# Kernel optimization log

Measured on AMD Instinct MI355X. Metric: run time of the kernel, lower is better.

The kernel has to match this reference:

```python
"""Hybrid bidirectional encoder trunk: DEPTH post-norm (DeepNorm) layers.

Each layer:
  x <- LN1(alpha*x + 0.5*SwiGLU_1(x))                  (macaron half-step FFN)
  x <- LN2(alpha*x + W_o [DiffAttn(x) ; SWA_sink(x)])   (parallel head groups)
  x <- LN3(alpha*x + 0.5*SwiGLU_2(x))                  (macaron half-step FFN)
The mixer uses ONE combined input projection whose columns are split into the
differential-attention head group and the windowed GQA (with sink logits) head
group; both groups use rotary positions; outputs are concatenated over head
groups and passed through ONE output projection.

Inputs: x (BATCH, SEQ, D_MODEL) float32, positions (BATCH, SEQ) int32, weights.
Output: (BATCH, SEQ, D_MODEL).
"""
import math
import jax, jax.numpy as jnp
from jax import lax

D_MODEL = 1024
BATCH = 16
SEQ = 4096
DEPTH = 4

HEAD_DIM = 64
MIX_WIDTH = D_MODEL
DIFF_WIDTH = MIX_WIDTH // 2
DIFF_HEADS = DIFF_WIDTH // (2 * HEAD_DIM)
SWA_WIDTH = MIX_WIDTH - DIFF_WIDTH
SWA_Q_HEADS = SWA_WIDTH // HEAD_DIM
SWA_KV_HEADS = 2
SWA_GROUP = SWA_Q_HEADS // SWA_KV_HEADS
WINDOW = 128
BLOCK = 128
D_FF = ((8 * D_MODEL // 3 + 127) // 128) * 128
ROPE_THETA = 10000.0
ALPHA = (2.0 * DEPTH) ** 0.25
BETA = (8.0 * DEPTH) ** -0.25
LN_EPS = 1e-5
RMS_EPS = 1e-5

DQ = DIFF_HEADS * 2 * HEAD_DIM
DK = DIFF_HEADS * 2 * HEAD_DIM
DV = DIFF_HEADS * 2 * HEAD_DIM
SQ = SWA_Q_HEADS * HEAD_DIM
SK = SWA_KV_HEADS * HEAD_DIM
SV = SWA_KV_HEADS * HEAD_DIM
IN_COLS = DQ + DK + DV + SQ + SK + SV


def layer_norm(x, g, b):
    xf = x.astype(jnp.float32)
    mu = jnp.mean(xf, axis=-1, keepdims=True)
    var = jnp.mean(jnp.square(xf - mu), axis=-1, keepdims=True)
    y = (xf - mu) * lax.rsqrt(var + LN_EPS) * g.astype(jnp.float32) + b.astype(jnp.float32)
    return y.astype(x.dtype)


def swiglu(x, w_in, w_out):
    h = x @ w_in
    gate, up = h[..., :D_FF], h[..., D_FF:]
    return (jax.nn.silu(gate) * up) @ w_out


def rope_tables(positions):
    inv = jnp.power(ROPE_THETA, -jnp.arange(0, HEAD_DIM, 2, dtype=jnp.float32) / HEAD_DIM)
    ang = positions.astype(jnp.float32)[..., None] * inv
    ang = jnp.concatenate([ang, ang], axis=-1)[:, :, None, :]
    return jnp.cos(ang), jnp.sin(ang)


def apply_rope(t, cos, sin):
    half = HEAD_DIM // 2
    t1, t2 = t[..., :half], t[..., half:]
    rot = jnp.concatenate([-t2, t1], axis=-1)
    return (t * cos.astype(t.dtype) + rot * sin.astype(t.dtype)).astype(t.dtype)


def diff_attention(q, k, v, lam, subln_g, lambda_init):
    """Bidirectional differential attention, swept over 128-query blocks.
    q, k: (B,S,H,2,Dh) (rotary applied); v: (B,S,H,2Dh); lam: scalar."""
    B, S = q.shape[0], q.shape[1]
    nb = S // BLOCK
    scale = HEAD_DIM ** -0.5
    qb = q.reshape(B, nb, BLOCK, DIFF_HEADS, 2, HEAD_DIM).transpose(1, 0, 2, 3, 4, 5)

    def one_block(q_blk):
        s = jnp.einsum('bqhcd,bkhcd->bhcqk', q_blk, k).astype(jnp.float32) * scale
        p = jax.nn.softmax(s, axis=-1)
        a = p[:, :, 0] - lam * p[:, :, 1]
        return jnp.einsum('bhqk,bkhe->bqhe', a.astype(v.dtype), v)

    o = lax.map(one_block, qb)
    o = o.transpose(1, 0, 2, 3, 4).reshape(B, S, DIFF_HEADS, 2 * HEAD_DIM)
    of = o.astype(jnp.float32)
    of = of * lax.rsqrt(jnp.mean(jnp.square(of), axis=-1, keepdims=True) + RMS_EPS)
    of = of * subln_g.astype(jnp.float32) * (1.0 - lambda_init)
    return of.astype(v.dtype).reshape(B, S, DIFF_WIDTH)


def band_mask(S):
    nb = S // BLOCK
    qpos = jnp.arange(nb)[:, None, None] * BLOCK + jnp.arange(BLOCK)[None, :, None]
    kpos = (jnp.arange(nb)[:, None, None] - 1) * BLOCK + jnp.arange(3 * BLOCK)[None, None, :]
    return (jnp.abs(qpos - kpos) <= WINDOW) & (kpos >= 0) & (kpos < S)


def swa_sink_attention(q, k, v, sink, mask):
    """Centred sliding-window GQA (|i-j| <= WINDOW) with a per-head sink logit,
    computed in banded blocks. q: (B,S,Hq,Dh); k, v: (B,S,Hkv,Dh); sink: (Hq,)."""
    B, S = q.shape[0], q.shape[1]
    nb = S // BLOCK
    scale = HEAD_DIM ** -0.5
    qb = q.reshape(B, nb, BLOCK, SWA_KV_HEADS, SWA_GROUP, HEAD_DIM)

    def band(t):
        tp = jnp.pad(t, ((0, 0), (BLOCK, BLOCK), (0, 0), (0, 0)))
        tp = tp.reshape(B, nb + 2, BLOCK, SWA_KV_HEADS, HEAD_DIM)
        return jnp.concatenate([tp[:, :-2], tp[:, 1:-1], tp[:, 2:]], axis=2)

    kb, vb = band(k), band(v)
    s = jnp.einsum('bnqhgd,bnkhd->bnhgqk', qb, kb).astype(jnp.float32) * scale
    s = jnp.where(mask[None, :, None, None, :, :], s, -jnp.inf)
    sk = sink.astype(jnp.float32).reshape(1, 1, SWA_KV_HEADS, SWA_GROUP, 1, 1)
    m = jnp.maximum(jnp.max(s, axis=-1, keepdims=True), sk)
    e = jnp.exp(s - m)
    p = e / (jnp.sum(e, axis=-1, keepdims=True) + jnp.exp(sk - m))
    o = jnp.einsum('bnhgqk,bnkhd->bnqhgd', p.astype(v.dtype), vb)
    return o.reshape(B, S, SWA_WIDTH)


def hybrid_mixer(x, cos, sin, mask, w_in, w_out, lam_vec, subln_g, sink, lambda_init):
    B, S = x.shape[0], x.shape[1]
    h = x @ w_in
    o0 = 0
    dq = h[..., o0:o0 + DQ]; o0 += DQ
    dk = h[..., o0:o0 + DK]; o0 += DK
    dv = h[..., o0:o0 + DV]; o0 += DV
    sq = h[..., o0:o0 + SQ]; o0 += SQ
    sk = h[..., o0:o0 + SK]; o0 += SK
    sv = h[..., o0:o0 + SV]

    dq = apply_rope(dq.reshape(B, S, 2 * DIFF_HEADS, HEAD_DIM), cos, sin)
    dk = apply_rope(dk.reshape(B, S, 2 * DIFF_HEADS, HEAD_DIM), cos, sin)
    dq = dq.reshape(B, S, DIFF_HEADS, 2, HEAD_DIM)
    dk = dk.reshape(B, S, DIFF_HEADS, 2, HEAD_DIM)
    dv = dv.reshape(B, S, DIFF_HEADS, 2 * HEAD_DIM)
    lv = lam_vec.astype(jnp.float32)
    lam = jnp.exp(jnp.sum(lv[0] * lv[1])) - jnp.exp(jnp.sum(lv[2] * lv[3])) + lambda_init
    y_diff = diff_attention(dq, dk, dv, lam, subln_g, lambda_init)

    sq = apply_rope(sq.reshape(B, S, SWA_Q_HEADS, HEAD_DIM), cos, sin)
    sk = apply_rope(sk.reshape(B, S, SWA_KV_HEADS, HEAD_DIM), cos, sin)
    sv = sv.reshape(B, S, SWA_KV_HEADS, HEAD_DIM)
    y_swa = swa_sink_attention(sq, sk, sv, sink, mask)

    return jnp.concatenate([y_diff, y_swa], axis=-1) @ w_out


def setup_inputs(seed: int = 0) -> dict:
    key = jax.random.key(seed)
    ks = jax.random.split(key, 14)
    f32 = jnp.float32
    x = jax.random.normal(ks[0], (BATCH, SEQ, D_MODEL), f32)
    positions = jnp.broadcast_to(jnp.arange(SEQ, dtype=jnp.int32)[None, :], (BATCH, SEQ))
    col_scale = jnp.concatenate([
        jnp.ones((DQ + DK,), f32), jnp.full((DV,), BETA, f32),
        jnp.ones((SQ + SK,), f32), jnp.full((SV,), BETA, f32)])
    w_in = jax.random.normal(ks[1], (DEPTH, D_MODEL, IN_COLS), f32) * (D_MODEL ** -0.5) * col_scale
    w_out = jax.random.normal(ks[2], (DEPTH, MIX_WIDTH, D_MODEL), f32) * (MIX_WIDTH ** -0.5) * BETA
    diff_lambda = jax.random.normal(ks[3], (DEPTH, 4, HEAD_DIM), f32) * 0.1
    diff_subln_g = 1.0 + 0.02 * jax.random.normal(ks[4], (DEPTH, 2 * HEAD_DIM), f32)
    swa_sink = 0.5 * jax.random.normal(ks[5], (DEPTH, SWA_Q_HEADS), f32)
    ffn1_w_in = jax.random.normal(ks[6], (DEPTH, D_MODEL, 2 * D_FF), f32) * (D_MODEL ** -0.5)
    ffn1_w_out = jax.random.normal(ks[7], (DEPTH, D_FF, D_MODEL), f32) * (D_FF ** -0.5) * BETA
    ffn2_w_in = jax.random.normal(ks[8], (DEPTH, D_MODEL, 2 * D_FF), f32) * (D_MODEL ** -0.5)
    ffn2_w_out = jax.random.normal(ks[9], (DEPTH, D_FF, D_MODEL), f32) * (D_FF ** -0.5) * BETA
    ln_g = 1.0 + 0.02 * jax.random.normal(ks[10], (DEPTH, 3, D_MODEL), f32)
    ln_b = 0.02 * jax.random.normal(ks[11], (DEPTH, 3, D_MODEL), f32)
    return {"x": x, "positions": positions, "w_in": w_in, "w_out": w_out,
            "diff_lambda": diff_lambda, "diff_subln_g": diff_subln_g, "swa_sink": swa_sink,
            "ffn1_w_in": ffn1_w_in, "ffn1_w_out": ffn1_w_out,
            "ffn2_w_in": ffn2_w_in, "ffn2_w_out": ffn2_w_out,
            "ln_g": ln_g, "ln_b": ln_b}


def reference(x, positions, w_in, w_out, diff_lambda, diff_subln_g, swa_sink,
              ffn1_w_in, ffn1_w_out, ffn2_w_in, ffn2_w_out, ln_g, ln_b):
    S = x.shape[1]
    cos, sin = rope_tables(positions)
    mask = band_mask(S)
    for l in range(DEPTH):
        lambda_init = 0.8 - 0.6 * math.exp(-0.3 * l)
        x = layer_norm(ALPHA * x + 0.5 * swiglu(x, ffn1_w_in[l], ffn1_w_out[l]), ln_g[l, 0], ln_b[l, 0])
        mix = hybrid_mixer(x, cos, sin, mask, w_in[l], w_out[l], diff_lambda[l],
                           diff_subln_g[l], swa_sink[l], lambda_init)
        x = layer_norm(ALPHA * x + mix, ln_g[l, 1], ln_b[l, 1])
        x = layer_norm(ALPHA * x + 0.5 * swiglu(x, ffn2_w_in[l], ffn2_w_out[l]), ln_g[l, 2], ln_b[l, 2])
    return x
```

## Files before the change

### kernel.hip

```cpp
#include <hip/hip_runtime.h>
#include <hip/hip_cooperative_groups.h>
#include <cstdio>
#include <cstdint>
#include <cmath>
namespace cg = cooperative_groups;
namespace pg8 {
#define PG8_LAS __attribute__((address_space(3)))
typedef unsigned short bf16_t;
typedef short bf16x8 __attribute__((ext_vector_type(8)));
typedef float f32x4 __attribute__((ext_vector_type(4)));
typedef unsigned u32x4 __attribute__((ext_vector_type(4)));
constexpr int BM = 256, BK = 64, HALF = 128, HTB = HALF * BK * 2  , STAGE_BYTES = 8 * HTB, NXCD = 8, WGM = 8;

__host__ __device__ __forceinline__ int lds_byte(int r, int c) { const int st = (r >> 4) * 2 + (c >> 5), rr = r & 15, cc = c & 31, ob = rr * 64 + cc * 2; return st * 1024 + (ob ^ (((ob >> 9) & 1) << 5)); }
__host__ __device__ __forceinline__ void stage_rc(int b, int& R, int& C) { const int st = b / 1024, sb = b % 1024, swz = sb ^ (((sb >> 9) & 1) << 5); R = (st >> 1) * 16 + swz / 64; C = (st & 1) * 32 + (swz % 64) / 2; }
__host__ __device__ __forceinline__ int perm32(int rho) { const int n = rho >> 4, i = rho & 15; return 8 * (i >> 2) + 4 * n + (i & 3); }

struct Unit { int pm, pn; };
struct Gemm { const bf16_t* A; const bf16_t* Bt; int M, N, K; };

struct StaticOrder {
    int nM, nN, nwg, G, c;
    __host__ __device__ void init(int M, int N, int G_, int c_) { nM = M / BM; nN = N / BM; nwg = nM * nN; G = G_; c = c_; }
    __host__ __device__ bool next(int i, Unit& u) const {
        const long L = (long)i * G + c; if (L >= nwg) return false;
        int wgid = (int)L; { const int q = nwg / NXCD, r = nwg % NXCD, xcd = wgid % NXCD, off = wgid / NXCD; wgid = (xcd < r ? xcd * (q + 1) : r * (q + 1) + (xcd - r) * q) + off; }
        const int nig = WGM * nN, gid = wgid / nig, fm = gid * WGM, gsz = (nM - fm) < WGM ? (nM - fm) : WGM;
        u.pm = fm + ((wgid % nig) % gsz); u.pn = (wgid % nig) / gsz; return true;
    }
    __device__ __forceinline__ void a_ready(const Unit&) const {}
    __device__ __forceinline__ void done(const Unit&) const {}
};

typedef float f32x2_t __attribute__((ext_vector_type(2))); typedef __bf16 bf16x2_t __attribute__((ext_vector_type(2)));
__device__ __forceinline__ unsigned cvtpk(float lo, float hi) { f32x2_t v = {lo, hi}; bf16x2_t b = __builtin_convertvector(v, bf16x2_t); return __builtin_bit_cast(unsigned, b); }
__device__ __forceinline__ float silu_f(float g) { return g * __builtin_amdgcn_rcpf(1.0f + __builtin_amdgcn_exp2f(-1.4426950408889634f * g)); }

typedef float f32x2v __attribute__((ext_vector_type(2)));
struct RowLN {
    const float* st; const float* cs; const float* bw;
    __device__ __forceinline__ void row(int r, float& a, float& c) const {
        if (st) { const f32x2v s = *(const f32x2v*)(st + 2 * (size_t)r); const float mu = s.x * (1.0f / 1024.0f), var = s.y * (1.0f / 1024.0f) - mu * mu; a = rsqrtf(var + 1e-5f); c = -a * mu; }
        else { a = 1.0f; c = 0.0f; }
    }
};
struct EpiSwiGLU {
    static constexpr bool PERM = true, AFTER_DRAIN = false;
    bf16_t* H; int ldh; RowLN ln;
    __device__ __forceinline__ void operator()(const f32x4 (&acc)[2][2][4][2], const Unit& u, int wr, int wc, int fr, int fq) const {
        const int row0 = u.pm * BM + wr * 64 + fr, col0 = u.pn * HALF + wc * 32 + 8 * fq, wrow0 = u.pn * BM + wc * 32 + 8 * fq;
        f32x4 cs[2][2], bw[2][2];
#pragma unroll
        for (int bj = 0; bj < 2; ++bj)
#pragma unroll
            for (int n = 0; n < 2; ++n) { const f32x4 z = (f32x4){0.f, 0.f, 0.f, 0.f}; cs[bj][n] = ln.st ? *(const f32x4*)(ln.cs + wrow0 + bj * HALF + 4 * n) : z; bw[bj][n] = ln.st ? *(const f32x4*)(ln.bw + wrow0 + bj * HALF + 4 * n) : z; }
#pragma unroll
        for (int ai = 0; ai < 2; ++ai)
#pragma unroll
            for (int m = 0; m < 4; ++m) {
                const int row = row0 + ai * HALF + m * 16; float a, c; ln.row(row, a, c);
                const f32x4 g0 = acc[ai][0][m][0] * a + cs[0][0] * c + bw[0][0], g1 = acc[ai][0][m][1] * a + cs[0][1] * c + bw[0][1];
                const f32x4 u0 = acc[ai][1][m][0] * a + cs[1][0] * c + bw[1][0], u1 = acc[ai][1][m][1] * a + cs[1][1] * c + bw[1][1];
                u32x4 w;
                w.x = cvtpk(silu_f(g0[0]) * u0[0], silu_f(g0[1]) * u0[1]); w.y = cvtpk(silu_f(g0[2]) * u0[2], silu_f(g0[3]) * u0[3]);
                w.z = cvtpk(silu_f(g1[0]) * u1[0], silu_f(g1[1]) * u1[1]); w.w = cvtpk(silu_f(g1[2]) * u1[2], silu_f(g1[3]) * u1[3]);
                *(u32x4*)(H + (size_t)row * ldh + col0) = w;
                if (m & 1) asm volatile("" ::: "memory");
            }
    }
};
struct EpiRes {
    static constexpr bool PERM = true, AFTER_DRAIN = false;
    const float* yprev; float* yout; bf16_t* yb; const float* st; const float* g; const float* b; float* st_new; float alpha, s;
    __device__ __forceinline__ void operator()(const f32x4 (&acc)[2][2][4][2], const Unit& u, int wr, int wc, int fr, int fq) const {
        const int row0 = u.pm * BM + wr * 64 + fr, col0 = u.pn * BM + wc * 32 + 8 * fq;
        f32x4 gv[2][2], bv[2][2];
#pragma unroll
        for (int bj = 0; bj < 2; ++bj)
#pragma unroll
            for (int n = 0; n < 2; ++n) { gv[bj][n] = st ? *(const f32x4*)(g + col0 + bj * HALF + 4 * n) : (f32x4){1.f, 1.f, 1.f, 1.f}; bv[bj][n] = st ? *(const f32x4*)(b + col0 + bj * HALF + 4 * n) : (f32x4){0.f, 0.f, 0.f, 0.f}; }
#pragma unroll
        for (int ai = 0; ai < 2; ++ai)
#pragma unroll
            for (int m = 0; m < 4; ++m) {
                const int row = row0 + ai * HALF + m * 16; const size_t off = (size_t)row * 1024 + col0;
                float a = 1.0f, mu = 0.0f;
                if (st) { const f32x2v sv = *(const f32x2v*)(st + 2 * (size_t)row); mu = sv.x * (1.0f / 1024.0f); a = rsqrtf(sv.y * (1.0f / 1024.0f) - mu * mu + 1e-5f); }
                float s1 = 0.f, s2 = 0.f;
#pragma unroll
                for (int bj = 0; bj < 2; ++bj) {
                    f32x4 y[2];
#pragma unroll
                    for (int n = 0; n < 2; ++n) { const f32x4 yp = *(const f32x4*)(yprev + off + bj * HALF + 4 * n);
                        const f32x4 x = (yp - mu) * a * gv[bj][n] + bv[bj][n];
                        y[n] = x * alpha + acc[ai][bj][m][n] * s;
                        *(f32x4*)(yout + off + bj * HALF + 4 * n) = y[n];
                        s1 += (y[n][0] + y[n][1]) + (y[n][2] + y[n][3]); s2 += (y[n][0] * y[n][0] + y[n][1] * y[n][1]) + (y[n][2] * y[n][2] + y[n][3] * y[n][3]); }
                    u32x4 w; w.x = cvtpk(y[0][0], y[0][1]); w.y = cvtpk(y[0][2], y[0][3]); w.z = cvtpk(y[1][0], y[1][1]); w.w = cvtpk(y[1][2], y[1][3]);
                    *(u32x4*)(yb + off + bj * HALF) = w;
                }
                s1 += __shfl_xor(s1, 16); s1 += __shfl_xor(s1, 32); s2 += __shfl_xor(s2, 16); s2 += __shfl_xor(s2, 32);
                if (fq == 0) { atomicAdd(st_new + 2 * (size_t)row, s1); atomicAdd(st_new + 2 * (size_t)row + 1, s2); }
                if (m & 1) asm volatile("" ::: "memory");
            }
    }
};
struct EpiQKV {
    static constexpr bool PERM = true, AFTER_DRAIN = false;
    bf16_t* O; const float* rope; float qscale; RowLN ln;
    __device__ __forceinline__ void operator()(const f32x4 (&acc)[2][2][4][2], const Unit& u, int wr, int wc, int fr, int fq) const {
        const int pn = u.pn, row0 = u.pm * BM + wr * 64 + fr, col0 = pn * BM + wc * 32 + 8 * fq, i0 = 16 * (wc & 1) + 4 * fq;
        const bool anyrope = (pn != 4 && pn != 5);
        const float sc = (pn < 2 || pn == 6 || pn == 7) ? qscale : 1.0f;
        f32x4 cs[2][2], bw[2][2];
#pragma unroll
        for (int bj = 0; bj < 2; ++bj)
#pragma unroll
            for (int n = 0; n < 2; ++n) { cs[bj][n] = *(const f32x4*)(ln.cs + col0 + bj * HALF + 4 * n); bw[bj][n] = *(const f32x4*)(ln.bw + col0 + bj * HALF + 4 * n); }
#pragma unroll
        for (int ai = 0; ai < 2; ++ai)
#pragma unroll
            for (int m = 0; m < 4; ++m) {
                const int row = row0 + ai * HALF + m * 16; float a, c; ln.row(row, a, c);
                f32x4 cs4 = (f32x4){1.f, 1.f, 1.f, 1.f}, sn = (f32x4){0.f, 0.f, 0.f, 0.f};
                if (anyrope) { cs4 = *(const f32x4*)(rope + (size_t)row * 64 + i0); sn = *(const f32x4*)(rope + (size_t)row * 64 + 32 + i0); }
#pragma unroll
                for (int bj = 0; bj < 2; ++bj) {
                    const bool rp = anyrope && !(pn == 8 && bj == 1);
                    f32x4 v0 = acc[ai][bj][m][0] * a + cs[bj][0] * c + bw[bj][0], v1 = acc[ai][bj][m][1] * a + cs[bj][1] * c + bw[bj][1];
                    if (rp) {
                        const f32x4 a0 = v0, a1 = v1;
                        v0[0] = a0[0] * cs4[0] - a0[1] * sn[0]; v0[1] = a0[1] * cs4[0] + a0[0] * sn[0];
                        v0[2] = a0[2] * cs4[1] - a0[3] * sn[1]; v0[3] = a0[3] * cs4[1] + a0[2] * sn[1];
                        v1[0] = a1[0] * cs4[2] - a1[1] * sn[2]; v1[1] = a1[1] * cs4[2] + a1[0] * sn[2];
                        v1[2] = a1[2] * cs4[3] - a1[3] * sn[3]; v1[3] = a1[3] * cs4[3] + a1[2] * sn[3];
                    }
                    v0 = v0 * sc; v1 = v1 * sc;
                    u32x4 w; w.x = cvtpk(v0[0], v0[1]); w.y = cvtpk(v0[2], v0[3]); w.z = cvtpk(v1[0], v1[1]); w.w = cvtpk(v1[2], v1[3]);
                    *(u32x4*)(O + (size_t)row * 2304 + col0 + bj * HALF) = w;
                }
            }
    }
};

template <class Epi, class Sched, bool ALIGN_EPI = false, bool SP2 = false>
__device__ __forceinline__ void gemm_phase(PG8_LAS unsigned char* lds, const Gemm g, const Sched& S, const Epi& E) {
    int tid_ = threadIdx.x; asm volatile("" : "+v"(tid_));
    const int tid = tid_, wid = __builtin_amdgcn_readfirstlane(tid >> 6), lane = tid & 63, wr = wid >> 2, wc = wid & 3, fr = lane & 15, fq = lane >> 4;
    const int K = g.K, nt = K / BK;
    unsigned voffA[2], voffB[2];
#pragma unroll
    for (int i = 0; i < 2; ++i) { int R, C; stage_rc(tid * 16 + i * 8192, R, C); const int Rb = Epi::PERM ? ((R & ~31) + perm32(R & 31)) : R;
        voffA[i] = (unsigned)(R * K + C) * 2u; voffB[i] = (unsigned)(Rb * K + C) * 2u; }
    const size_t kstep = (size_t)(BK * 2);
    const size_t hstep = (size_t)HALF * K * 2;
    const size_t tstep = 2 * hstep;
    const unsigned ldsw = (unsigned)wid * 1024u;
    const int aoff = lds_byte(wr * 64 + fr, fq * 8), boff = lds_byte(wc * 32 + fr, fq * 8);
#define PG8_SA(b, h) (((b) * 2 + (h)) * HTB)
#define PG8_SB(b, h) ((4 + (b) * 2 + (h)) * HTB)
#define PG8_STAGE(bufoff, gbase, voff) do { _Pragma("unroll") for (int _i = 0; _i < 2; ++_i) \
        __builtin_amdgcn_global_load_lds((const unsigned*)((const char*)(gbase) + (voff)[_i]), (PG8_LAS unsigned*)(lds + (bufoff) + ldsw + _i * 8192), 16, 0, 0); } while (0)
#define PG8_LDA(dst, b, h) do { _Pragma("unroll") for (int m = 0; m < 4; ++m) _Pragma("unroll") for (int k = 0; k < 2; ++k) dst[m][k] = *(const PG8_LAS bf16x8*)(lds + PG8_SA(b, h) + aoff + m * 2048 + k * 1024); } while (0)
#define PG8_LDB(dst, b, h) do { _Pragma("unroll") for (int n = 0; n < 2; ++n) _Pragma("unroll") for (int k = 0; k < 2; ++k) dst[n][k] = *(const PG8_LAS bf16x8*)(lds + PG8_SB(b, h) + boff + n * 2048 + k * 1024); } while (0)
#define PG8_MMA(ai, bj, At, Bt) do { __builtin_amdgcn_s_setprio(1); _Pragma("unroll") for (int m = 0; m < 4; ++m) _Pragma("unroll") for (int n = 0; n < 2; ++n) _Pragma("unroll") for (int k = 0; k < 2; ++k) \
        acc[ai][bj][m][n] = __builtin_amdgcn_mfma_f32_16x16x32_bf16(Bt[n][k], At[m][k], acc[ai][bj][m][n], 0, 0, 0); __builtin_amdgcn_s_setprio(0); } while (0)
#define PG8_WAIT_V(n) asm volatile("s_waitcnt vmcnt(" #n ")" ::: "memory")
#define PG8_WAIT_L(n) asm volatile("s_waitcnt lgkmcnt(" #n ")" ::: "memory")
#define PG8_BAR __builtin_amdgcn_s_barrier()
#define PG8_SCHED __builtin_amdgcn_sched_barrier(0)
    Unit cur, nxt; int ui = 0;
    if (!S.next(0, cur)) return;
    f32x4 acc[2][2][4][2];
#pragma unroll
    for (int a = 0; a < 2; ++a)
#pragma unroll
        for (int b = 0; b < 2; ++b)
#pragma unroll
            for (int m = 0; m < 4; ++m)
#pragma unroll
                for (int n = 0; n < 2; ++n) acc[a][b][m][n] = (f32x4){0.f, 0.f, 0.f, 0.f};
    bf16x8 At[4][2], B0[2][2], B1[2][2];
    const char* cA = (const char*)g.A + (size_t)cur.pm * tstep; const char* cB = (const char*)g.Bt + (size_t)cur.pn * tstep;
    S.a_ready(cur);
    if constexpr (SP2) {
        PG8_STAGE(PG8_SB(0, 0), cB, voffB); PG8_STAGE(PG8_SB(0, 1), cB + hstep, voffB); PG8_STAGE(PG8_SA(0, 0), cA, voffA); PG8_STAGE(PG8_SA(0, 1), cA + hstep, voffA);
        if (wr == 1) PG8_BAR;
        PG8_WAIT_V(2); PG8_BAR;
        PG8_STAGE(PG8_SB(1, 0), cB + kstep, voffB); PG8_STAGE(PG8_SA(1, 0), cA + kstep, voffA); PG8_STAGE(PG8_SB(1, 1), cB + hstep + kstep, voffB);
        PG8_WAIT_V(6); PG8_BAR;
    } else {
        PG8_STAGE(PG8_SB(0, 0), cB, voffB); PG8_STAGE(PG8_SA(0, 0), cA, voffA); PG8_STAGE(PG8_SB(0, 1), cB + hstep, voffB); PG8_STAGE(PG8_SA(0, 1), cA + hstep, voffA);
        if (wr == 1) PG8_BAR;
        PG8_WAIT_V(4); PG8_BAR;
        PG8_STAGE(PG8_SB(1, 0), cB + kstep, voffB); PG8_STAGE(PG8_SA(1, 0), cA + kstep, voffA); PG8_STAGE(PG8_SB(1, 1), cB + hstep + kstep, voffB);
        PG8_WAIT_V(6); PG8_BAR;
    }
    for (;;) {
        const bool has_next = S.next(ui + 1, nxt);
        const char* nA = has_next ? (const char*)g.A + (size_t)nxt.pm * tstep : cA; const char* nB = has_next ? (const char*)g.Bt + (size_t)nxt.pn * tstep : cB;
        for (int t = 0; t < nt; t += 2) {
            const bool last = (t == nt - 2);
            const char* a1 = cA + (size_t)(t + 1) * kstep;
            const char* a2 = last ? nA : cA + (size_t)(t + 2) * kstep; const char* b2 = last ? nB : cB + (size_t)(t + 2) * kstep;
            const char* a3 = a2 + kstep; const char* b3 = b2 + kstep;
            if (last && has_next) S.a_ready(nxt);
            if constexpr (SP2) {
            PG8_LDB(B0, 0, 0); PG8_LDB(B1, 0, 1); PG8_SCHED; PG8_LDA(At, 0, 0); PG8_STAGE(PG8_SA(1, 1), a1 + hstep, voffA);
            PG8_WAIT_V(8); PG8_WAIT_L(0); PG8_BAR; PG8_MMA(0, 0, At, B0); PG8_MMA(0, 1, At, B1); PG8_BAR; PG8_SCHED;
            PG8_LDA(At, 0, 1); PG8_STAGE(PG8_SB(0, 0), b2, voffB); PG8_STAGE(PG8_SB(0, 1), b2 + hstep, voffB); PG8_STAGE(PG8_SA(0, 0), a2, voffA);
            PG8_WAIT_V(8); PG8_WAIT_L(0); PG8_BAR; PG8_MMA(1, 0, At, B0); PG8_MMA(1, 1, At, B1); PG8_BAR; PG8_SCHED;
            PG8_LDB(B0, 1, 0); PG8_LDB(B1, 1, 1); PG8_SCHED; PG8_LDA(At, 1, 0); PG8_STAGE(PG8_SA(0, 1), a2 + hstep, voffA);
            PG8_WAIT_V(8); PG8_WAIT_L(0); PG8_BAR; PG8_MMA(0, 0, At, B0); PG8_MMA(0, 1, At, B1); PG8_BAR; PG8_SCHED;
            PG8_LDA(At, 1, 1); PG8_STAGE(PG8_SB(1, 0), b3, voffB); PG8_STAGE(PG8_SB(1, 1), b3 + hstep, voffB); PG8_STAGE(PG8_SA(1, 0), a3, voffA);
            PG8_WAIT_V(8); PG8_WAIT_L(0); PG8_BAR; PG8_MMA(1, 0, At, B0); PG8_MMA(1, 1, At, B1); PG8_BAR; PG8_SCHED;
            } else {
            PG8_LDB(B0, 0, 0); PG8_SCHED; PG8_LDA(At, 0, 0); PG8_STAGE(PG8_SA(1, 1), a1 + hstep, voffA);
            PG8_WAIT_L(8); PG8_BAR; PG8_WAIT_L(0); PG8_MMA(0, 0, At, B0); PG8_BAR; PG8_SCHED;
            PG8_LDB(B1, 0, 1); PG8_STAGE(PG8_SB(0, 0), b2, voffB);
            PG8_BAR; PG8_WAIT_L(0); PG8_MMA(0, 1, At, B1); PG8_BAR;
            PG8_LDA(At, 0, 1); PG8_STAGE(PG8_SA(0, 0), a2, voffA);
            PG8_BAR; PG8_WAIT_L(0); PG8_MMA(1, 0, At, B0); PG8_BAR; PG8_SCHED;
            PG8_STAGE(PG8_SB(0, 1), b2 + hstep, voffB);
            PG8_WAIT_V(6); PG8_BAR; PG8_MMA(1, 1, At, B1); PG8_BAR;
            PG8_LDB(B0, 1, 0); PG8_SCHED; PG8_LDA(At, 1, 0); PG8_STAGE(PG8_SA(0, 1), a2 + hstep, voffA);
            PG8_WAIT_L(8); PG8_BAR; PG8_WAIT_L(0); PG8_MMA(0, 0, At, B0); PG8_BAR; PG8_SCHED;
            PG8_LDB(B1, 1, 1); PG8_STAGE(PG8_SB(1, 0), b3, voffB);
            PG8_BAR; PG8_WAIT_L(0); PG8_MMA(0, 1, At, B1); PG8_BAR;
            PG8_LDA(At, 1, 1); PG8_STAGE(PG8_SA(1, 0), a3, voffA);
            PG8_BAR; PG8_WAIT_L(0); PG8_MMA(1, 0, At, B0); PG8_BAR; PG8_SCHED;
            PG8_STAGE(PG8_SB(1, 1), b3 + hstep, voffB);
            PG8_WAIT_V(6); PG8_BAR; PG8_MMA(1, 1, At, B1); PG8_BAR;
            }
        }
        if constexpr (ALIGN_EPI) { if (wr == 0) PG8_BAR; }
        if constexpr (!Epi::AFTER_DRAIN) { E(acc, cur, wr, wc, fr, fq); S.done(cur); }
        if (!has_next) break;
#pragma unroll
        for (int a = 0; a < 2; ++a)
#pragma unroll
            for (int b = 0; b < 2; ++b)
#pragma unroll
                for (int m = 0; m < 4; ++m)
#pragma unroll
                    for (int n = 0; n < 2; ++n) acc[a][b][m][n] = (f32x4){0.f, 0.f, 0.f, 0.f};
        cur = nxt; cA = nA; cB = nB; ++ui;
        if constexpr (ALIGN_EPI) { if (wr == 1) PG8_BAR; }
    }
    PG8_WAIT_V(0);
    if constexpr (!ALIGN_EPI) { if (wr == 0) PG8_BAR; }
    PG8_BAR;
    if constexpr (Epi::AFTER_DRAIN) { E.fused(acc, cur, wr, wc, fr, fq, lds, wid, lane); S.done(cur); }
#undef PG8_SA
#undef PG8_SB
#undef PG8_STAGE
#undef PG8_LDA
#undef PG8_LDB
#undef PG8_MMA
#undef PG8_WAIT_V
#undef PG8_WAIT_L
#undef PG8_BAR
#undef PG8_SCHED
}
}

namespace att {
using pg8::bf16_t; using pg8::bf16x8; using pg8::f32x4; using pg8::u32x4; using pg8::cvtpk;
#define ALDS __attribute__((address_space(3)))
typedef float f32x16 __attribute__((ext_vector_type(16)));
typedef short s16x4 __attribute__((ext_vector_type(4)));
typedef unsigned u32x2 __attribute__((ext_vector_type(2)));
constexpr int PITCH = 2304;
constexpr float THR = 8.0f;
__device__ __forceinline__ void glds16(const void* gsrc, unsigned lds_dst) { unsigned keep;
    asm volatile("s_mov_b32 %0, m0\n\ts_mov_b32 m0, %2\n\ts_nop 0\n\tglobal_load_lds_dwordx4 %1, off\n\ts_mov_b32 m0, %0" : "=&s"(keep) : "v"(gsrc), "s"(lds_dst) : "memory"); }
__device__ __forceinline__ unsigned rfl(unsigned v) { return (unsigned)__builtin_amdgcn_readfirstlane((int)v); }
__device__ __forceinline__ int pi23(int x) { return (x & ~12) | ((x & 4) << 1) | ((x & 8) >> 1); }
__device__ __forceinline__ s16x4 vtr(const ALDS unsigned char* p) { return __builtin_bit_cast(s16x4, __builtin_amdgcn_ds_read_tr16_b64_v4i16((ALDS s16x4*)p)); }
__device__ __forceinline__ float halfswap_max(float v) { auto rr = __builtin_amdgcn_permlane32_swap(__float_as_uint(v), __float_as_uint(v), false, false); return fmaxf(__uint_as_float(rr[0]), __uint_as_float(rr[1])); }
__device__ __forceinline__ float halfswap_sum(float v) { auto rr = __builtin_amdgcn_permlane32_swap(__float_as_uint(v), __float_as_uint(v), false, false); return __uint_as_float(rr[0]) + __uint_as_float(rr[1]); }

template <int DV, bool BAND>
__device__ __forceinline__ float attn_core(ALDS unsigned char* ring, const int wid, const int lane,
                                           const bf16_t* Qw, const bf16_t* ksrc, const bf16_t* vsrc, const int koff,
                                           const int t0, const int t1, const int tq, const int qpos, const float m_init, float l, f32x16 (&o)[DV / 32]) {
    constexpr int NDB = DV / 32, SLOT = (DV == 128) ? 32768 : 16384, VOFF = (DV == 128) ? 16384 : 8192, ROWB = DV * 2, NP = (DV == 128) ? 4 : 2;
    const int r32 = lane & 31, hi = lane >> 5;
    const unsigned ring_a = (unsigned)(uintptr_t)ring;
    bf16x8 qr[4];
#pragma unroll
    for (int d0 = 0; d0 < 4; ++d0) qr[d0] = *(const bf16x8*)(Qw + (size_t)r32 * PITCH + d0 * 16 + hi * 8);
#define ATT_ISSUE(t_, so_) do { const size_t go_ = (size_t)(t_) * (64 * PITCH); const unsigned d_ = ring_a + (unsigned)(so_) + (unsigned)wid * 1024u; \
        glds16(ksrc + go_, rfl(d_)); \
        if (DV == 128) { glds16(ksrc + go_ + 64, rfl(d_ + 8192u)); glds16(vsrc + go_, rfl(ring_a + (unsigned)(so_) + (unsigned)VOFF + (unsigned)wid * 2048u)); \
                         glds16(vsrc + go_ + 4 * PITCH, rfl(ring_a + (unsigned)(so_) + (unsigned)VOFF + (unsigned)wid * 2048u + 1024u)); } \
        else { glds16(vsrc + go_, rfl(d_ + (unsigned)VOFF)); } } while (0)
    ATT_ISSUE(t0, 0);
    { const int tn = (t0 + 1 < t1) ? t0 + 1 : t1 - 1; ATT_ISSUE(tn, SLOT); }
    const int g = (lane >> 4) & 1, q4 = (lane & 15) >> 2, p = lane & 3, sw = (DV == 128) ? q4 : (q4 >> 1);
    int va[NDB];
#pragma unroll
    for (int db = 0; db < NDB; ++db) va[db] = VOFF + (8 * hi + q4) * ROWB + ((db ^ sw) << 6) + (2 * g + (p >> 1)) * 16 + 8 * (p & 1);
    const int ka = koff + hi * 1024 + r32 * 16;
    float m = m_init;
    f32x16 negm;
#pragma unroll
    for (int r = 0; r < 16; ++r) negm[r] = -m;
#pragma unroll
    for (int db = 0; db < NDB; ++db)
#pragma unroll
        for (int r = 0; r < 16; ++r) o[db][r] = 0.f;
    int s_cur = 0, s_n2 = 2 * SLOT;
    for (int t = t0; t < t1; ++t) {
        asm volatile("s_waitcnt vmcnt(%0)" :: "n"(NP) : "memory");
        asm volatile("s_waitcnt lgkmcnt(0)\n\ts_barrier" ::: "memory");
        { const int tn = (t + 2 < t1) ? t + 2 : t1 - 1; ATT_ISSUE(tn, s_n2); }
        const ALDS unsigned char* sb = ring + s_cur;
        f32x16 p0 = negm, p1 = negm;
        bf16x8 kf[8];
#pragma unroll
        for (int d0 = 0; d0 < 4; ++d0) { kf[2 * d0] = *(const ALDS bf16x8*)(sb + ka + d0 * 2048); kf[2 * d0 + 1] = *(const ALDS bf16x8*)(sb + ka + d0 * 2048 + 512); }
        s16x4 vlo[2][4], vhh[2][4];
#pragma unroll
        for (int ks = 0; ks < 4; ++ks) { vlo[0][ks] = vtr(sb + va[0] + ks * (16 * ROWB)); vhh[0][ks] = vtr(sb + va[0] + ks * (16 * ROWB) + 4 * ROWB); }
        __builtin_amdgcn_sched_barrier(0);
#pragma unroll
        for (int d0 = 0; d0 < 4; ++d0) {
            p0 = __builtin_amdgcn_mfma_f32_32x32x16_bf16(kf[2 * d0], qr[d0], p0, 0, 0, 0);
            p1 = __builtin_amdgcn_mfma_f32_32x32x16_bf16(kf[2 * d0 + 1], qr[d0], p1, 0, 0, 0);
        }
        if (BAND) {
            if (t == tq - 2 || t == tq + 2) {
                const int rel0 = t * 64 + 8 * hi - qpos;
#pragma unroll
                for (int r = 0; r < 16; ++r) { const int rel = rel0 + 16 * (r >> 3) + (r & 7);
                    if (rel < -128 || rel > 128) p0[r] = -INFINITY;
                    if (rel + 32 < -128 || rel + 32 > 128) p1[r] = -INFINITY; }
            }
        }
        float mx = fmaxf(p0[0], p1[0]);
#pragma unroll
        for (int r = 1; r < 16; ++r) mx = fmaxf(fmaxf(mx, p0[r]), p1[r]);
        mx = halfswap_max(mx);
        const bool first = (!BAND) && (t == t0);
        const float dl = first ? mx : ((mx > THR) ? mx : 0.f);
        if (__any(dl != 0.f)) {
            m += dl;
#pragma unroll
            for (int r = 0; r < 16; ++r) { p0[r] -= dl; p1[r] -= dl; negm[r] = -m; }
            const float f = first ? 1.f : __builtin_amdgcn_exp2f(-dl);
            l *= f;
#pragma unroll
            for (int db = 0; db < NDB; ++db)
#pragma unroll
                for (int r = 0; r < 16; ++r) o[db][r] *= f;
        }
        float s0 = 0.f, s1 = 0.f;
#pragma unroll
        for (int r = 0; r < 16; ++r) { p0[r] = __builtin_amdgcn_exp2f(p0[r]); p1[r] = __builtin_amdgcn_exp2f(p1[r]); s0 += p0[r]; s1 += p1[r]; }
        l += s0 + s1;
        bf16x8 pf[4];
        { u32x4 w;
          w.x = cvtpk(p0[0], p0[1]); w.y = cvtpk(p0[2], p0[3]); w.z = cvtpk(p0[4], p0[5]); w.w = cvtpk(p0[6], p0[7]); pf[0] = __builtin_bit_cast(bf16x8, w);
          w.x = cvtpk(p0[8], p0[9]); w.y = cvtpk(p0[10], p0[11]); w.z = cvtpk(p0[12], p0[13]); w.w = cvtpk(p0[14], p0[15]); pf[1] = __builtin_bit_cast(bf16x8, w);
          w.x = cvtpk(p1[0], p1[1]); w.y = cvtpk(p1[2], p1[3]); w.z = cvtpk(p1[4], p1[5]); w.w = cvtpk(p1[6], p1[7]); pf[2] = __builtin_bit_cast(bf16x8, w);
          w.x = cvtpk(p1[8], p1[9]); w.y = cvtpk(p1[10], p1[11]); w.z = cvtpk(p1[12], p1[13]); w.w = cvtpk(p1[14], p1[15]); pf[3] = __builtin_bit_cast(bf16x8, w); }
#pragma unroll
        for (int db = 0; db < NDB; ++db) {
            if (db + 1 < NDB) {
#pragma unroll
                for (int ks = 0; ks < 4; ++ks) { vlo[(db + 1) & 1][ks] = vtr(sb + va[db + 1] + ks * (16 * ROWB)); vhh[(db + 1) & 1][ks] = vtr(sb + va[db + 1] + ks * (16 * ROWB) + 4 * ROWB); }
            }
            __builtin_amdgcn_sched_barrier(0);
#pragma unroll
            for (int ks = 0; ks < 4; ++ks) {
                const s16x4 lo = vlo[db & 1][ks], hh = vhh[db & 1][ks];
                const bf16x8 vf = (bf16x8){lo[0], lo[1], lo[2], lo[3], hh[0], hh[1], hh[2], hh[3]};
                o[db] = __builtin_amdgcn_mfma_f32_32x32x16_bf16(vf, pf[ks], o[db], 0, 0, 0);
            }
        }
        s_cur = (s_cur == 2 * SLOT) ? 0 : s_cur + SLOT; s_n2 = (s_n2 == 2 * SLOT) ? 0 : s_n2 + SLOT;
    }
    asm volatile("s_waitcnt vmcnt(0) lgkmcnt(0)\n\ts_barrier" ::: "memory");
#undef ATT_ISSUE
    return l;
}

__device__ __forceinline__ void diff_unit(ALDS unsigned char* ring, const int wid, int lane, const bf16_t* qkv, bf16_t* ymix, const int u, const float lam, const float post, const float* subg) {
    asm volatile("" : "+v"(lane));
    const int bh = u >> 5, qb = u & 31, b = bh >> 2, h = bh & 3, comp = wid >> 2, wq = wid & 3, r32 = lane & 31, hi = lane >> 5;
    const size_t rowbase = (size_t)b * 4096;
    const int q0 = qb * 128 + wq * 32;
    const bf16_t* Qw = qkv + (rowbase + q0) * PITCH + h * 128 + comp * 64;
    const bf16_t* ksrc = qkv + (rowbase + pi23(lane)) * PITCH + 512 + h * 128 + wid * 8;
    const bf16_t* vsrc = qkv + (rowbase + 8 * wid + (lane >> 4)) * PITCH + 1024 + h * 128 + (((lane & 15) ^ ((lane >> 4) << 2)) * 8);
    f32x16 o[4];
    float l = attn_core<128, false>(ring, wid, lane, Qw, ksrc, vsrc, comp * 8192, 0, 64, 0, 0, 0.f, 0.f, o);
    l = halfswap_sum(l);
    const float inv = 1.0f / l;
    ALDS f32x4* X = (ALDS f32x4*)ring + (size_t)wq * (16 * 64);
    if (comp == 1) {
#pragma unroll
        for (int db = 0; db < 4; ++db)
#pragma unroll
            for (int rq = 0; rq < 4; ++rq) X[(db * 4 + rq) * 64 + lane] = (f32x4){o[db][4 * rq] * inv, o[db][4 * rq + 1] * inv, o[db][4 * rq + 2] * inv, o[db][4 * rq + 3] * inv};
    }
    asm volatile("s_waitcnt lgkmcnt(0)\n\ts_barrier" ::: "memory");
    if (comp == 0) {
        float ss = 0.f;
#pragma unroll
        for (int db = 0; db < 4; ++db)
#pragma unroll
            for (int rq = 0; rq < 4; ++rq) { const f32x4 o2 = X[(db * 4 + rq) * 64 + lane];
#pragma unroll
                for (int e = 0; e < 4; ++e) { const float d = o[db][4 * rq + e] * inv - lam * o2[e]; o[db][4 * rq + e] = d; ss += d * d; } }
        ss = halfswap_sum(ss);
        const float rs = rsqrtf(ss * (1.0f / 128.0f) + 1e-5f) * post;
        bf16_t* orow = ymix + (rowbase + q0 + r32) * 1024 + h * 128 + 4 * hi;
#pragma unroll
        for (int db = 0; db < 4; ++db)
#pragma unroll
            for (int rq = 0; rq < 4; ++rq) { const f32x4 gv = *(const f32x4*)(subg + 32 * db + 8 * rq + 4 * hi);
                u32x2 w; w.x = cvtpk(o[db][4 * rq] * rs * gv[0], o[db][4 * rq + 1] * rs * gv[1]); w.y = cvtpk(o[db][4 * rq + 2] * rs * gv[2], o[db][4 * rq + 3] * rs * gv[3]);
                *(u32x2*)(orow + 32 * db + 8 * rq) = w; }
    }
    asm volatile("s_waitcnt lgkmcnt(0)\n\ts_barrier" ::: "memory");
}

__device__ __forceinline__ void swa_unit(ALDS unsigned char* ring, const int wid, int lane, const bf16_t* qkv, bf16_t* ymix, const int u, const float* sink) {
    asm volatile("" : "+v"(lane));
    const int bkv = u >> 6, qblk = u & 63, b = bkv >> 1, kvh = bkv & 1, head = kvh * 4 + (wid >> 1), r32 = lane & 31, hi = lane >> 5;
    const size_t rowbase = (size_t)b * 4096;
    const int q0 = qblk * 64 + (wid & 1) * 32;
    const bf16_t* Qw = qkv + (rowbase + q0) * PITCH + 1536 + head * 64;
    const bf16_t* ksrc = qkv + (rowbase + pi23(lane)) * PITCH + 2048 + kvh * 64 + wid * 8;
    const bf16_t* vsrc = qkv + (rowbase + 8 * wid + (lane >> 3)) * PITCH + 2176 + kvh * 64 + (((lane & 7) ^ (((lane >> 4) & 1) << 2)) * 8);
    const int t0 = (qblk - 2 > 0) ? qblk - 2 : 0, t1 = ((qblk + 2 < 63) ? qblk + 2 : 63) + 1;
    f32x16 o[2];
    float l = attn_core<64, true>(ring, wid, lane, Qw, ksrc, vsrc, 0, t0, t1, qblk, q0 + r32, sink[head] * 1.4426950408889634f, (hi == 0) ? 1.0f : 0.0f, o);
    l = halfswap_sum(l);
    const float inv = 1.0f / l;
    bf16_t* orow = ymix + (rowbase + q0 + r32) * 1024 + 512 + head * 64 + 4 * hi;
#pragma unroll
    for (int db = 0; db < 2; ++db)
#pragma unroll
        for (int rq = 0; rq < 4; ++rq) { u32x2 w; w.x = cvtpk(o[db][4 * rq] * inv, o[db][4 * rq + 1] * inv); w.y = cvtpk(o[db][4 * rq + 2] * inv, o[db][4 * rq + 3] * inv);
            *(u32x2*)(orow + 32 * db + 8 * rq) = w; }
}
}

#ifndef REP_ATT
#define REP_ATT 1
#endif
#ifndef REP_G1
#define REP_G1 1
#endif
#ifndef REP_SYNC
#define REP_SYNC 1
#endif
#ifndef REP_LN
#define REP_LN 1
#endif
#ifndef REP_PRO
#define REP_PRO 1
#endif
constexpr int NWAVES = 8;
constexpr int M = 65536, D = 1024, FF = 2816, NIN = 2304, SEQ = 4096, DEPTH = 4;
constexpr size_t MiB = 1u << 20;
constexpr size_t W1_OFF = 0, W1_B = (size_t)2 * FF * D * 2, W2_OFF = W1_OFF + W1_B, W2_B = (size_t)D * FF * 2, WIN_OFF = W2_OFF + W2_B, WIN_B = (size_t)NIN * D * 2,
                 WO_OFF = WIN_OFF + WIN_B, WO_B = (size_t)D * D * 2, W3_OFF = WO_OFF + WO_B, W4_OFF = W3_OFF + W1_B, WL_STRIDE = W4_OFF + W2_B;
constexpr size_t WS_W = 0, WS_ROPE = 160 * MiB, WS_XB = 176 * MiB, WS_H = 304 * MiB, WS_YM = 656 * MiB, WS_CSBW = 784 * MiB, WS_ST = 785 * MiB, WS_END = 786 * MiB;
constexpr int CSBW_N = 2 * FF;
static_assert((size_t)DEPTH * 3 * 2 * CSBW_N * 4 <= MiB && (size_t)2 * M * 2 * 4 <= MiB, "aux map");
static_assert(WL_STRIDE * DEPTH <= WS_ROPE && WS_ROPE + (size_t)M * 64 * 4 <= WS_XB && WS_XB + (size_t)M * D * 2 <= WS_H && WS_H + (size_t)M * FF * 2 <= WS_YM && WS_YM + (size_t)M * D * 2 <= WS_END, "d_ws map");
constexpr int LDS_BYTES = 147456;
constexpr float ALPHA = 1.681792830507429f;
constexpr float QSCALE = 0.125f * 1.4426950408889634f;

typedef unsigned short bf16;
typedef float f32x4 __attribute__((ext_vector_type(4)));
typedef unsigned v4u __attribute__((ext_vector_type(4)));
typedef unsigned v2u __attribute__((ext_vector_type(2)));
using pg8::cvtpk;

struct Args { const float* in[13]; float* out; unsigned char* ws; float inv[32]; float lam_init[4]; };

__device__ __forceinline__ float wave_sum(float v) {
#pragma unroll
    for (int o = 1; o < 64; o <<= 1) v += __shfl_xor(v, o);
    return v;
}
__device__ __forceinline__ int src_col(int type, int n) {
    if (type == 1) { const int pn = n >> 8, w = n & 255; return (w < 128) ? (128 * pn + w) : (FF + 128 * pn + (w - 128)); }
    if (type == 2) { const bool rp = (n < 1024) || (n >= 1536 && n < 2176); return rp ? ((n & ~63) + ((n & 63) >> 1) + 32 * (n & 1)) : n; }
    return n;
}
__device__ __forceinline__ void transpose_item(const float* W, int K, int N, int type, const float* gk, bf16* WT, ALDS float* scr, int item, int lane) {
    const int nblk = N / 32, kb = item / nblk, nb = item % nblk, k0 = 64 * kb, n0 = 32 * nb;
    const int sc = src_col(type, n0 + (lane & 31));
#pragma unroll 8
    for (int i = 0; i < 32; ++i) { const int kk = 2 * i + (lane >> 5); scr[kk * 33 + (lane & 31)] = W[(size_t)(k0 + kk) * N + sc] * (gk ? gk[k0 + kk] : 1.0f); }
    asm volatile("s_waitcnt lgkmcnt(0)" ::: "memory");
    const int c = lane & 7;
#pragma unroll
    for (int j = 0; j < 4; ++j) { const int n = (lane >> 3) + 8 * j; const ALDS float* s = scr + (8 * c) * 33 + n;
        v4u o; o.x = cvtpk(s[0 * 33], s[1 * 33]); o.y = cvtpk(s[2 * 33], s[3 * 33]); o.z = cvtpk(s[4 * 33], s[5 * 33]); o.w = cvtpk(s[6 * 33], s[7 * 33]);
        *(v4u*)(WT + (size_t)(n0 + n) * K + k0 + 8 * c) = o; }
    asm volatile("s_waitcnt lgkmcnt(0)" ::: "memory");
}
__device__ __forceinline__ void sincos_f32angle(float ang, float& c, float& s) {
    const double a = (double)ang, k = __builtin_rint(a * 0.63661977236758134308);
    double r = __builtin_fma(-k, 1.57079632679489655800e+00, a); r = __builtin_fma(-k, 6.12323399573676603587e-17, r);
    const double r2 = r * r;
    double sp = -1.0 / 1307674368000.0; sp = sp * r2 + 1.0 / 6227020800.0; sp = sp * r2 - 1.0 / 39916800.0; sp = sp * r2 + 1.0 / 362880.0; sp = sp * r2 - 1.0 / 5040.0; sp = sp * r2 + 1.0 / 120.0; sp = sp * r2 - 1.0 / 6.0;
    const double sn = r + r * r2 * sp;
    double cp = 1.0 / 20922789888000.0; cp = cp * r2 - 1.0 / 87178291200.0; cp = cp * r2 + 1.0 / 479001600.0; cp = cp * r2 - 1.0 / 3628800.0; cp = cp * r2 + 1.0 / 40320.0; cp = cp * r2 - 1.0 / 720.0; cp = cp * r2 + 1.0 / 24.0; cp = cp * r2 - 0.5;
    const double cn = 1.0 + r2 * cp;
    const int q = ((int)k) & 3;
    const double cc = (q == 0) ? cn : (q == 1) ? -sn : (q == 2) ? -cn : sn;
    const double ss = (q == 0) ? sn : (q == 1) ? cn : (q == 2) ? -sn : -cn;
    c = (float)cc; s = (float)ss;
}
__device__ __forceinline__ void ln_row(const float* xrow, const float* g, const float* bta, float* orow, bf16* brow, int lane) {
    asm volatile("" : "+v"(lane));
    const f32x4* xr = (const f32x4*)xrow + lane;
    f32x4 v[4]; float s = 0.f;
#pragma unroll
    for (int j = 0; j < 4; ++j) { v[j] = xr[64 * j]; s += (v[j][0] + v[j][1]) + (v[j][2] + v[j][3]); }
    const float mean = wave_sum(s) * (1.f / D); float s2 = 0.f;
#pragma unroll
    for (int j = 0; j < 4; ++j) { v[j] = v[j] - mean; s2 += (v[j][0] * v[j][0] + v[j][1] * v[j][1]) + (v[j][2] * v[j][2] + v[j][3] * v[j][3]); }
    const float rstd = 1.0f / sqrtf(wave_sum(s2) * (1.f / D) + 1e-5f);
#pragma unroll
    for (int j = 0; j < 4; ++j) { const f32x4 gg = *((const f32x4*)g + lane + 64 * j), bb = *((const f32x4*)bta + lane + 64 * j);
        const f32x4 y = v[j] * rstd * gg + bb;
        *((f32x4*)orow + lane + 64 * j) = y;
        v2u w; w.x = cvtpk(y[0], y[1]); w.y = cvtpk(y[2], y[3]); *((v2u*)brow + lane + 64 * j) = w; }
}

__global__ void __launch_bounds__(NWAVES * 64, 2) fwd_megakernel(Args args) {
    extern __shared__ __attribute__((aligned(16))) unsigned char lds_raw[];
    cg::grid_group grid = cg::this_grid();
#define GSYNC() do { for (int rs_ = 0; rs_ < REP_SYNC; ++rs_) grid.sync(); } while (0)
    ALDS unsigned char* lds = (ALDS unsigned char*)lds_raw;
    const int tid = threadIdx.x, lane = tid & 63, wave = __builtin_amdgcn_readfirstlane(tid >> 6);
    const int G = gridDim.x, bx = blockIdx.x, vcu = (G % 8 == 0) ? (bx % 8) * (G / 8) + bx / 8 : bx;
    unsigned char* ws = args.ws;
    const float* x_in = args.in[0]; const int* positions = (const int*)args.in[1];
    float* out = args.out;
    bf16* XB = (bf16*)(ws + WS_XB); bf16* HB = (bf16*)(ws + WS_H); bf16* QKV = (bf16*)(ws + WS_H); bf16* YM = (bf16*)(ws + WS_YM);
    float* ROPE = (float*)(ws + WS_ROPE); float* CSBW = (float*)(ws + WS_CSBW); float* ST = (float*)(ws + WS_ST);
    const int gw = vcu * NWAVES + wave, NGW = G * NWAVES;

    for (int rep = 0; rep < REP_PRO; ++rep) {
        ALDS float* scr = (ALDS float*)(lds + wave * 16384);
        constexpr int I1 = (D / 64) * (2 * FF / 32), I2 = (FF / 64) * (D / 32), I3 = (D / 64) * (NIN / 32), I4 = (D / 64) * (D / 32), IL = 2 * I1 + 2 * I2 + I3 + I4;
        for (int it = gw; it < IL * DEPTH; it += NGW) {
            const int l = it / IL; int r = it % IL;
            unsigned char* wl = ws + WS_W + (size_t)l * WL_STRIDE;
            if (r < I1) { transpose_item(args.in[7] + (size_t)l * D * 2 * FF, D, 2 * FF, 1, (l > 0) ? args.in[11] + (size_t)((l - 1) * 3 + 2) * D : nullptr, (bf16*)(wl + W1_OFF), scr, r, lane); continue; } r -= I1;
            if (r < I2) { transpose_item(args.in[8] + (size_t)l * FF * D, FF, D, 0, nullptr, (bf16*)(wl + W2_OFF), scr, r, lane); continue; } r -= I2;
            if (r < I3) { transpose_item(args.in[2] + (size_t)l * D * NIN, D, NIN, 2, args.in[11] + (size_t)(l * 3) * D, (bf16*)(wl + WIN_OFF), scr, r, lane); continue; } r -= I3;
            if (r < I4) { transpose_item(args.in[3] + (size_t)l * D * D, D, D, 0, nullptr, (bf16*)(wl + WO_OFF), scr, r, lane); continue; } r -= I4;
            if (r < I1) { transpose_item(args.in[9] + (size_t)l * D * 2 * FF, D, 2 * FF, 1, args.in[11] + (size_t)(l * 3 + 1) * D, (bf16*)(wl + W3_OFF), scr, r, lane); continue; } r -= I1;
            transpose_item(args.in[10] + (size_t)l * FF * D, FF, D, 0, nullptr, (bf16*)(wl + W4_OFF), scr, r, lane);
        }
        const size_t gt = (size_t)vcu * (NWAVES * 64) + tid, GT = (size_t)G * NWAVES * 64;
        for (size_t i = gt; i < (size_t)M * D / 4; i += GT) { const f32x4 v = *((const f32x4*)x_in + i); v2u w; w.x = cvtpk(v[0], v[1]); w.y = cvtpk(v[2], v[3]); *((v2u*)XB + i) = w; }
        for (size_t i = gt; i < (size_t)M * 32; i += GT) { const int row = (int)(i >> 5), k = (int)(i & 31); float c, s; sincos_f32angle((float)positions[row] * args.inv[k], c, s);
            ROPE[(size_t)row * 64 + k] = c; ROPE[(size_t)row * 64 + 32 + k] = s; }
        for (size_t i = gt; i < (size_t)M * 2; i += GT) ST[i] = 0.f;
        {
            ALDS float* red = (ALDS float*)(lds + 131072);
            constexpr int CG0 = 2 * FF / 64, CG1 = NIN / 64, CGL = 2 * CG0 + CG1;
            for (int cgi = vcu; cgi < CGL * DEPTH; cgi += G) {
                const int l = cgi / CGL; int r = cgi % CGL; int j = 0;
                if (r >= CG0) { r -= CG0; j = 1; if (r >= CG1) { r -= CG1; j = 2; } }
                const int lnidx = (j == 0) ? (l - 1) * 3 + 2 : (j == 1) ? l * 3 : l * 3 + 1;
                if (lnidx < 0) continue;
                const int N = (j == 1) ? NIN : 2 * FF, type = (j == 1) ? 2 : 1;
                const float* W = (j == 0) ? args.in[7] + (size_t)l * D * 2 * FF : (j == 1) ? args.in[2] + (size_t)l * D * NIN : args.in[9] + (size_t)l * D * 2 * FF;
                const float* gk = args.in[11] + (size_t)lnidx * D; const float* bk = args.in[12] + (size_t)lnidx * D;
                const int n = r * 64 + lane, sc = src_col(type, n);
                float c1 = 0.f, b1 = 0.f;
#pragma unroll 16
                for (int k = wave * 128; k < wave * 128 + 128; ++k) { const float w = W[(size_t)k * N + sc]; const float gw = gk[k] * w;
                    c1 += __uint_as_float(cvtpk(gw, 0.f) << 16); b1 += bk[k] * w; }
                red[(wave * 64 + lane) * 2] = c1; red[(wave * 64 + lane) * 2 + 1] = b1;
                __syncthreads();
                if (wave == 0) { float cc = 0.f, bb = 0.f;
#pragma unroll
                    for (int w8 = 0; w8 < 8; ++w8) { cc += red[(w8 * 64 + lane) * 2]; bb += red[(w8 * 64 + lane) * 2 + 1]; }
                    float* dst = CSBW + (size_t)((l * 3 + j) * 2) * CSBW_N; dst[n] = cc; dst[CSBW_N + n] = bb; }
                __syncthreads();
            }
        }
    }
    GSYNC();

#define ZERO_ST(buf_) do { int t_ = tid; asm volatile("" : "+v"(t_)); float* z_ = ST + (size_t)(buf_) * M * 2; for (int i_ = vcu * (NWAVES * 64) + t_; i_ < M * 2; i_ += G * NWAVES * 64) z_[i_] = 0.f; } while (0)
    for (int l = 0; l < DEPTH; ++l) {
        unsigned char* wl = ws + WS_W + (size_t)l * WL_STRIDE;
        const float* lng = args.in[11]; const float* lnb = args.in[12];
        { const int k = 3 * l; ZERO_ST(k & 1);
          const float* cb = CSBW + (size_t)((l * 3 + 0) * 2) * CSBW_N;
          pg8::Gemm g{XB, (const bf16*)(wl + W1_OFF), M, 2 * FF, D}; pg8::StaticOrder S; S.init(M, 2 * FF, G, bx);
          pg8::EpiSwiGLU E{HB, FF, pg8::RowLN{(k == 0) ? nullptr : ST + (size_t)((k - 1) & 1) * M * 2, cb, cb + CSBW_N}};
          for (int rep = 0; rep < REP_G1; ++rep) pg8::gemm_phase<pg8::EpiSwiGLU, pg8::StaticOrder, true, true>(lds, g, S, E); }
        GSYNC();
        { const int k = 3 * l;
          pg8::Gemm g{HB, (const bf16*)(wl + W2_OFF), M, D, FF}; pg8::StaticOrder S; S.init(M, D, G, bx);
          pg8::EpiRes E{(k == 0) ? x_in : (const float*)out, out, XB, (k == 0) ? nullptr : ST + (size_t)((k - 1) & 1) * M * 2, lng + (size_t)(k > 0 ? k - 1 : 0) * D, lnb + (size_t)(k > 0 ? k - 1 : 0) * D, ST + (size_t)(k & 1) * M * 2, ALPHA, 0.5f};
          pg8::gemm_phase<pg8::EpiRes, pg8::StaticOrder, true, true>(lds, g, S, E); }
        GSYNC();
        { const int k = 3 * l + 1; ZERO_ST(k & 1);
          const float* cb = CSBW + (size_t)((l * 3 + 1) * 2) * CSBW_N;
          pg8::Gemm g{XB, (const bf16*)(wl + WIN_OFF), M, NIN, D}; pg8::StaticOrder S; S.init(M, NIN, G, bx);
          pg8::EpiQKV E{QKV, ROPE, QSCALE, pg8::RowLN{ST + (size_t)((k - 1) & 1) * M * 2, cb, cb + CSBW_N}};
          pg8::gemm_phase<pg8::EpiQKV, pg8::StaticOrder, true, true>(lds, g, S, E); }
        GSYNC();
        {
            const float* lv = args.in[4] + (size_t)l * 256;
            int la = lane; asm volatile("" : "+v"(la));
            const float a1 = wave_sum(lv[la] * lv[64 + la]), a2 = wave_sum(lv[128 + la] * lv[192 + la]);
            const float lam_init = args.lam_init[l], lam = expf(a1) - expf(a2) + lam_init;
            const float* subg = args.in[5] + (size_t)l * 128; const float* sink = args.in[6] + (size_t)l * 8;
            for (int rep = 0; rep < REP_ATT; ++rep) {
            for (int u = vcu; u < 2048; u += G) att::diff_unit(lds, wave, lane, QKV, YM, u, lam, 1.0f - lam_init, subg);
            for (int u = vcu; u < 2048; u += G) att::swa_unit(lds, wave, lane, QKV, YM, u, sink);
            }
        }
        GSYNC();
        { const int k = 3 * l + 1;
          pg8::Gemm g{YM, (const bf16*)(wl + WO_OFF), M, D, D}; pg8::StaticOrder S; S.init(M, D, G, bx);
          pg8::EpiRes E{out, out, XB, ST + (size_t)((k - 1) & 1) * M * 2, lng + (size_t)(k - 1) * D, lnb + (size_t)(k - 1) * D, ST + (size_t)(k & 1) * M * 2, ALPHA, 1.0f};
          pg8::gemm_phase<pg8::EpiRes, pg8::StaticOrder, true, true>(lds, g, S, E); }
        GSYNC();
        { const int k = 3 * l + 2; ZERO_ST(k & 1);
          const float* cb = CSBW + (size_t)((l * 3 + 2) * 2) * CSBW_N;
          pg8::Gemm g{XB, (const bf16*)(wl + W3_OFF), M, 2 * FF, D}; pg8::StaticOrder S; S.init(M, 2 * FF, G, bx);
          pg8::EpiSwiGLU E{HB, FF, pg8::RowLN{ST + (size_t)((k - 1) & 1) * M * 2, cb, cb + CSBW_N}};
          for (int rep = 0; rep < REP_G1; ++rep) pg8::gemm_phase<pg8::EpiSwiGLU, pg8::StaticOrder, true, true>(lds, g, S, E); }
        GSYNC();
        { const int k = 3 * l + 2;
          pg8::Gemm g{HB, (const bf16*)(wl + W4_OFF), M, D, FF}; pg8::StaticOrder S; S.init(M, D, G, bx);
          pg8::EpiRes E{out, out, XB, ST + (size_t)((k - 1) & 1) * M * 2, lng + (size_t)(k - 1) * D, lnb + (size_t)(k - 1) * D, ST + (size_t)(k & 1) * M * 2, ALPHA, 0.5f};
          pg8::gemm_phase<pg8::EpiRes, pg8::StaticOrder, true, true>(lds, g, S, E); }
        GSYNC();
    }
    for (int m = gw; m < M; m += NGW) ln_row(out + (size_t)m * D, args.in[11] + (size_t)11 * D, args.in[12] + (size_t)11 * D, out + (size_t)m * D, XB + (size_t)m * D, lane);
}

extern "C" void kernel_launch(void* const* d_in, const int* in_sizes, int n_in, void* d_out, int out_size, void* d_ws, size_t ws_size, hipStream_t stream) {
    static int grid = 0;
    if (grid == 0) {
        if (n_in != 13 || in_sizes[0] != M * D || out_size != M * D || ws_size < WS_END) { fprintf(stderr, "kernel_launch: unexpected shapes (n_in %d, in0 %d, out %d, ws %zu); nothing launched\n", n_in, n_in > 0 ? in_sizes[0] : -1, out_size, ws_size); grid = -1; return; }
        int dev = 0, cus = 0, per_cu = 0;
        if (hipGetDevice(&dev) != hipSuccess || hipDeviceGetAttribute(&cus, hipDeviceAttributeMultiprocessorCount, dev) != hipSuccess) { grid = -1; return; }
        if (hipFuncSetAttribute((const void*)fwd_megakernel, hipFuncAttributeMaxDynamicSharedMemorySize, LDS_BYTES) != hipSuccess) { fprintf(stderr, "kernel_launch: hipFuncSetAttribute failed\n"); grid = -1; return; }
        if (hipOccupancyMaxActiveBlocksPerMultiprocessor(&per_cu, (const void*)fwd_megakernel, NWAVES * 64, LDS_BYTES) != hipSuccess || per_cu < 1) { fprintf(stderr, "kernel_launch: occupancy query gives %d\n", per_cu); per_cu = 1; }
        (void)hipGetLastError();
        grid = cus * 1;
    }
    if (grid < 0) return;
    Args a{};
    for (int i = 0; i < 13; ++i) a.in[i] = (const float*)d_in[i];
    a.out = (float*)d_out; a.ws = (unsigned char*)d_ws;
    for (int i = 0; i < 32; ++i) a.inv[i] = (float)pow(10000.0, -(double)(2 * i) / 64.0);
    for (int l = 0; l < 4; ++l) a.lam_init[l] = (float)(0.8 - 0.6 * exp(-0.3 * (double)l));
    void* kargs[] = {&a};
    const hipError_t e = hipLaunchCooperativeKernel((const void*)fwd_megakernel, dim3(grid), dim3(NWAVES * 64), kargs, LDS_BYTES, stream);
    if (e != hipSuccess) fprintf(stderr, "kernel_launch: cooperative launch failed: %s (grid %d)\n", hipGetErrorString(e), grid);
}
```

Baseline: 16.69 ms.

## Store residual stream in fp16 only, use f16 MFMA for LN-folded GEMMs, pipeline attention PV

The fp32 residual copy in the output buffer is dropped. The residual stream now lives only as an fp16 activation that is read back and un-normalised in each residual epilogue, and the final LayerNorm reads that fp16 row. GEMMs whose activations are this fp16 stream (FFN-in and QKV) switch to f16 MFMA with f16-converted weights, so that the bf16 dual copy is no longer needed. The attention PV loop is reordered so the exp/convert for the next 8-wide P slice overlaps the MFMAs of the current slice, with explicit sched_group_barriers. Together these cut fp32 read/write traffic per residual epilogue, at the risk of fp16 range and precision loss on a residual that grows by alpha each layer.

```diff
diff --git a/kernel.hip b/kernel.hip
--- a/kernel.hip
+++ b/kernel.hip
@@ -34,6 +34,12 @@
 
 typedef float f32x2_t __attribute__((ext_vector_type(2))); typedef __bf16 bf16x2_t __attribute__((ext_vector_type(2)));
 __device__ __forceinline__ unsigned cvtpk(float lo, float hi) { f32x2_t v = {lo, hi}; bf16x2_t b = __builtin_convertvector(v, bf16x2_t); return __builtin_bit_cast(unsigned, b); }
+typedef _Float16 f16x8 __attribute__((ext_vector_type(8))); typedef _Float16 f16x2_t __attribute__((ext_vector_type(2)));
+template <bool F16> __device__ __forceinline__ f32x4 mma16(bf16x8 a, bf16x8 b, f32x4 c) {
+    if constexpr (F16) return __builtin_amdgcn_mfma_f32_16x16x32_f16(__builtin_bit_cast(f16x8, a), __builtin_bit_cast(f16x8, b), c, 0, 0, 0);
+    else return __builtin_amdgcn_mfma_f32_16x16x32_bf16(a, b, c, 0, 0, 0);
+}
+__device__ __forceinline__ unsigned cvtpk_h(float lo, float hi) { f16x2_t v = {(_Float16)lo, (_Float16)hi}; return __builtin_bit_cast(unsigned, v); }
 __device__ __forceinline__ float silu_f(float g) { return g * __builtin_amdgcn_rcpf(1.0f + __builtin_amdgcn_exp2f(-1.4426950408889634f * g)); }
 
 typedef float f32x2v __attribute__((ext_vector_type(2)));
@@ -45,7 +51,7 @@
     }
 };
 struct EpiSwiGLU {
-    static constexpr bool PERM = true, AFTER_DRAIN = false;
+    static constexpr bool PERM = true, AFTER_DRAIN = false, F16 = true;
     bf16_t* H; int ldh; RowLN ln;
     __device__ __forceinline__ void operator()(const f32x4 (&acc)[2][2][4][2], const Unit& u, int wr, int wc, int fr, int fq) const {
         const int row0 = u.pm * BM + wr * 64 + fr, col0 = u.pn * HALF + wc * 32 + 8 * fq, wrow0 = u.pn * BM + wc * 32 + 8 * fq;
@@ -70,8 +76,8 @@
     }
 };
 struct EpiRes {
-    static constexpr bool PERM = true, AFTER_DRAIN = false;
-    const float* yprev; float* yout; bf16_t* yb; const float* st; const float* g; const float* b; float* st_new; float alpha, s;
+    static constexpr bool PERM = true, AFTER_DRAIN = false, F16 = false;
+    const float* x0; bf16_t* yh; const float* st; const float* g; const float* b; float* st_new; float alpha, s;
     __device__ __forceinline__ void operator()(const f32x4 (&acc)[2][2][4][2], const Unit& u, int wr, int wc, int fr, int fq) const {
         const int row0 = u.pm * BM + wr * 64 + fr, col0 = u.pn * BM + wc * 32 + 8 * fq;
         f32x4 gv[2][2], bv[2][2];
@@ -89,15 +95,17 @@
                 float s1 = 0.f, s2 = 0.f;
 #pragma unroll
                 for (int bj = 0; bj < 2; ++bj) {
+                    f32x4 yp[2];
+                    if (st) { const f16x8 hv = *(const f16x8*)(yh + off + bj * HALF);
+                        yp[0] = (f32x4){(float)hv[0], (float)hv[1], (float)hv[2], (float)hv[3]}; yp[1] = (f32x4){(float)hv[4], (float)hv[5], (float)hv[6], (float)hv[7]}; }
+                    else { yp[0] = *(const f32x4*)(x0 + off + bj * HALF); yp[1] = *(const f32x4*)(x0 + off + bj * HALF + 4); }
                     f32x4 y[2];
 #pragma unroll
-                    for (int n = 0; n < 2; ++n) { const f32x4 yp = *(const f32x4*)(yprev + off + bj * HALF + 4 * n);
-                        const f32x4 x = (yp - mu) * a * gv[bj][n] + bv[bj][n];
+                    for (int n = 0; n < 2; ++n) { const f32x4 x = (yp[n] - mu) * a * gv[bj][n] + bv[bj][n];
                         y[n] = x * alpha + acc[ai][bj][m][n] * s;
-                        *(f32x4*)(yout + off + bj * HALF + 4 * n) = y[n];
                         s1 += (y[n][0] + y[n][1]) + (y[n][2] + y[n][3]); s2 += (y[n][0] * y[n][0] + y[n][1] * y[n][1]) + (y[n][2] * y[n][2] + y[n][3] * y[n][3]); }
-                    u32x4 w; w.x = cvtpk(y[0][0], y[0][1]); w.y = cvtpk(y[0][2], y[0][3]); w.z = cvtpk(y[1][0], y[1][1]); w.w = cvtpk(y[1][2], y[1][3]);
-                    *(u32x4*)(yb + off + bj * HALF) = w;
+                    u32x4 w; w.x = cvtpk_h(y[0][0], y[0][1]); w.y = cvtpk_h(y[0][2], y[0][3]); w.z = cvtpk_h(y[1][0], y[1][1]); w.w = cvtpk_h(y[1][2], y[1][3]);
+                    *(u32x4*)(yh + off + bj * HALF) = w;
                 }
                 s1 += __shfl_xor(s1, 16); s1 += __shfl_xor(s1, 32); s2 += __shfl_xor(s2, 16); s2 += __shfl_xor(s2, 32);
                 if (fq == 0) { atomicAdd(st_new + 2 * (size_t)row, s1); atomicAdd(st_new + 2 * (size_t)row + 1, s2); }
@@ -106,7 +114,7 @@
     }
 };
 struct EpiQKV {
-    static constexpr bool PERM = true, AFTER_DRAIN = false;
+    static constexpr bool PERM = true, AFTER_DRAIN = false, F16 = true;
     bf16_t* O; const float* rope; float qscale; RowLN ln;
     __device__ __forceinline__ void operator()(const f32x4 (&acc)[2][2][4][2], const Unit& u, int wr, int wc, int fr, int fq) const {
         const int pn = u.pn, row0 = u.pm * BM + wr * 64 + fr, col0 = pn * BM + wc * 32 + 8 * fq, i0 = 16 * (wc & 1) + 4 * fq;
@@ -164,7 +172,7 @@
 #define PG8_LDA(dst, b, h) do { _Pragma("unroll") for (int m = 0; m < 4; ++m) _Pragma("unroll") for (int k = 0; k < 2; ++k) dst[m][k] = *(const PG8_LAS bf16x8*)(lds + PG8_SA(b, h) + aoff + m * 2048 + k * 1024); } while (0)
 #define PG8_LDB(dst, b, h) do { _Pragma("unroll") for (int n = 0; n < 2; ++n) _Pragma("unroll") for (int k = 0; k < 2; ++k) dst[n][k] = *(const PG8_LAS bf16x8*)(lds + PG8_SB(b, h) + boff + n * 2048 + k * 1024); } while (0)
 #define PG8_MMA(ai, bj, At, Bt) do { __builtin_amdgcn_s_setprio(1); _Pragma("unroll") for (int m = 0; m < 4; ++m) _Pragma("unroll") for (int n = 0; n < 2; ++n) _Pragma("unroll") for (int k = 0; k < 2; ++k) \
-        acc[ai][bj][m][n] = __builtin_amdgcn_mfma_f32_16x16x32_bf16(Bt[n][k], At[m][k], acc[ai][bj][m][n], 0, 0, 0); __builtin_amdgcn_s_setprio(0); } while (0)
+        acc[ai][bj][m][n] = mma16<Epi::F16>(Bt[n][k], At[m][k], acc[ai][bj][m][n]); __builtin_amdgcn_s_setprio(0); } while (0)
 #define PG8_WAIT_V(n) asm volatile("s_waitcnt vmcnt(" #n ")" ::: "memory")
 #define PG8_WAIT_L(n) asm volatile("s_waitcnt lgkmcnt(" #n ")" ::: "memory")
 #define PG8_BAR __builtin_amdgcn_s_barrier()
@@ -320,9 +328,9 @@
         bf16x8 kf[8];
 #pragma unroll
         for (int d0 = 0; d0 < 4; ++d0) { kf[2 * d0] = *(const ALDS bf16x8*)(sb + ka + d0 * 2048); kf[2 * d0 + 1] = *(const ALDS bf16x8*)(sb + ka + d0 * 2048 + 512); }
-        s16x4 vlo[2][4], vhh[2][4];
-#pragma unroll
-        for (int ks = 0; ks < 4; ++ks) { vlo[0][ks] = vtr(sb + va[0] + ks * (16 * ROWB)); vhh[0][ks] = vtr(sb + va[0] + ks * (16 * ROWB) + 4 * ROWB); }
+        s16x4 vlo[2][NDB], vhh[2][NDB];
+#pragma unroll
+        for (int db = 0; db < NDB; ++db) { vlo[0][db] = vtr(sb + va[db]); vhh[0][db] = vtr(sb + va[db] + 4 * ROWB); }
         __builtin_amdgcn_sched_barrier(0);
 #pragma unroll
         for (int d0 = 0; d0 < 4; ++d0) {
@@ -355,30 +363,41 @@
 #pragma unroll
                 for (int r = 0; r < 16; ++r) o[db][r] *= f;
         }
-        float s0 = 0.f, s1 = 0.f;
-#pragma unroll
-        for (int r = 0; r < 16; ++r) { p0[r] = __builtin_amdgcn_exp2f(p0[r]); p1[r] = __builtin_amdgcn_exp2f(p1[r]); s0 += p0[r]; s1 += p1[r]; }
-        l += s0 + s1;
-        bf16x8 pf[4];
-        { u32x4 w;
-          w.x = cvtpk(p0[0], p0[1]); w.y = cvtpk(p0[2], p0[3]); w.z = cvtpk(p0[4], p0[5]); w.w = cvtpk(p0[6], p0[7]); pf[0] = __builtin_bit_cast(bf16x8, w);
-          w.x = cvtpk(p0[8], p0[9]); w.y = cvtpk(p0[10], p0[11]); w.z = cvtpk(p0[12], p0[13]); w.w = cvtpk(p0[14], p0[15]); pf[1] = __builtin_bit_cast(bf16x8, w);
-          w.x = cvtpk(p1[0], p1[1]); w.y = cvtpk(p1[2], p1[3]); w.z = cvtpk(p1[4], p1[5]); w.w = cvtpk(p1[6], p1[7]); pf[2] = __builtin_bit_cast(bf16x8, w);
-          w.x = cvtpk(p1[8], p1[9]); w.y = cvtpk(p1[10], p1[11]); w.z = cvtpk(p1[12], p1[13]); w.w = cvtpk(p1[14], p1[15]); pf[3] = __builtin_bit_cast(bf16x8, w); }
-#pragma unroll
-        for (int db = 0; db < NDB; ++db) {
-            if (db + 1 < NDB) {
-#pragma unroll
-                for (int ks = 0; ks < 4; ++ks) { vlo[(db + 1) & 1][ks] = vtr(sb + va[db + 1] + ks * (16 * ROWB)); vhh[(db + 1) & 1][ks] = vtr(sb + va[db + 1] + ks * (16 * ROWB) + 4 * ROWB); }
+        float ssum = 0.f;
+        bf16x8 pf;
+#define ATT_EXP_SLICE(P_, B_, DST_) do { u32x4 w_; \
+        P_[B_ + 0] = __builtin_amdgcn_exp2f(P_[B_ + 0]); P_[B_ + 1] = __builtin_amdgcn_exp2f(P_[B_ + 1]); P_[B_ + 2] = __builtin_amdgcn_exp2f(P_[B_ + 2]); P_[B_ + 3] = __builtin_amdgcn_exp2f(P_[B_ + 3]); \
+        P_[B_ + 4] = __builtin_amdgcn_exp2f(P_[B_ + 4]); P_[B_ + 5] = __builtin_amdgcn_exp2f(P_[B_ + 5]); P_[B_ + 6] = __builtin_amdgcn_exp2f(P_[B_ + 6]); P_[B_ + 7] = __builtin_amdgcn_exp2f(P_[B_ + 7]); \
+        ssum += ((P_[B_ + 0] + P_[B_ + 1]) + (P_[B_ + 2] + P_[B_ + 3])) + ((P_[B_ + 4] + P_[B_ + 5]) + (P_[B_ + 6] + P_[B_ + 7])); \
+        w_.x = cvtpk(P_[B_ + 0], P_[B_ + 1]); w_.y = cvtpk(P_[B_ + 2], P_[B_ + 3]); w_.z = cvtpk(P_[B_ + 4], P_[B_ + 5]); w_.w = cvtpk(P_[B_ + 6], P_[B_ + 7]); DST_ = __builtin_bit_cast(bf16x8, w_); } while (0)
+        ATT_EXP_SLICE(p0, 0, pf);
+        __builtin_amdgcn_sched_barrier(0);
+#pragma unroll
+        for (int ks = 0; ks < 4; ++ks) {
+            bf16x8 pfn = pf;
+            if (ks + 1 < 4) {
+#pragma unroll
+                for (int db = 0; db < NDB; ++db) { vlo[(ks + 1) & 1][db] = vtr(sb + va[db] + (ks + 1) * (16 * ROWB)); vhh[(ks + 1) & 1][db] = vtr(sb + va[db] + (ks + 1) * (16 * ROWB) + 4 * ROWB); }
+            }
+#pragma unroll
+            for (int db = 0; db < NDB; ++db) {
+                const s16x4 lo = vlo[ks & 1][db], hh = vhh[ks & 1][db];
+                const bf16x8 vf = (bf16x8){lo[0], lo[1], lo[2], lo[3], hh[0], hh[1], hh[2], hh[3]};
+                o[db] = __builtin_amdgcn_mfma_f32_32x32x16_bf16(vf, pf, o[db], 0, 0, 0);
+            }
+            if (ks == 0) ATT_EXP_SLICE(p0, 8, pfn);
+            if (ks == 1) ATT_EXP_SLICE(p1, 0, pfn);
+            if (ks == 2) ATT_EXP_SLICE(p1, 8, pfn);
+            if (ks + 1 < 4) {
+                __builtin_amdgcn_sched_group_barrier(0x100, 2 * NDB, 0);
+#pragma unroll
+                for (int db = 0; db < NDB; ++db) { __builtin_amdgcn_sched_group_barrier(0x008, 1, 0); __builtin_amdgcn_sched_group_barrier(0x002, 20 / NDB, 0); }
             }
             __builtin_amdgcn_sched_barrier(0);
-#pragma unroll
-            for (int ks = 0; ks < 4; ++ks) {
-                const s16x4 lo = vlo[db & 1][ks], hh = vhh[db & 1][ks];
-                const bf16x8 vf = (bf16x8){lo[0], lo[1], lo[2], lo[3], hh[0], hh[1], hh[2], hh[3]};
-                o[db] = __builtin_amdgcn_mfma_f32_32x32x16_bf16(vf, pf[ks], o[db], 0, 0, 0);
-            }
+            pf = pfn;
         }
+#undef ATT_EXP_SLICE
+        l += ssum;
         s_cur = (s_cur == 2 * SLOT) ? 0 : s_cur + SLOT; s_n2 = (s_n2 == 2 * SLOT) ? 0 : s_n2 + SLOT;
     }
     asm volatile("s_waitcnt vmcnt(0) lgkmcnt(0)\n\ts_barrier" ::: "memory");
@@ -495,7 +514,7 @@
     if (type == 2) { const bool rp = (n < 1024) || (n >= 1536 && n < 2176); return rp ? ((n & ~63) + ((n & 63) >> 1) + 32 * (n & 1)) : n; }
     return n;
 }
-__device__ __forceinline__ void transpose_item(const float* W, int K, int N, int type, const float* gk, bf16* WT, ALDS float* scr, int item, int lane) {
+template <bool F16> __device__ __forceinline__ void transpose_item(const float* W, int K, int N, int type, const float* gk, bf16* WT, ALDS float* scr, int item, int lane) {
     const int nblk = N / 32, kb = item / nblk, nb = item % nblk, k0 = 64 * kb, n0 = 32 * nb;
     const int sc = src_col(type, n0 + (lane & 31));
 #pragma unroll 8
@@ -504,7 +523,8 @@
     const int c = lane & 7;
 #pragma unroll
     for (int j = 0; j < 4; ++j) { const int n = (lane >> 3) + 8 * j; const ALDS float* s = scr + (8 * c) * 33 + n;
-        v4u o; o.x = cvtpk(s[0 * 33], s[1 * 33]); o.y = cvtpk(s[2 * 33], s[3 * 33]); o.z = cvtpk(s[4 * 33], s[5 * 33]); o.w = cvtpk(s[6 * 33], s[7 * 33]);
+        v4u o; if (F16) { o.x = pg8::cvtpk_h(s[0 * 33], s[1 * 33]); o.y = pg8::cvtpk_h(s[2 * 33], s[3 * 33]); o.z = pg8::cvtpk_h(s[4 * 33], s[5 * 33]); o.w = pg8::cvtpk_h(s[6 * 33], s[7 * 33]); }
+        else { o.x = cvtpk(s[0 * 33], s[1 * 33]); o.y = cvtpk(s[2 * 33], s[3 * 33]); o.z = cvtpk(s[4 * 33], s[5 * 33]); o.w = cvtpk(s[6 * 33], s[7 * 33]); }
         *(v4u*)(WT + (size_t)(n0 + n) * K + k0 + 8 * c) = o; }
     asm volatile("s_waitcnt lgkmcnt(0)" ::: "memory");
 }
@@ -536,6 +556,21 @@
         const f32x4 y = v[j] * rstd * gg + bb;
         *((f32x4*)orow + lane + 64 * j) = y;
         v2u w; w.x = cvtpk(y[0], y[1]); w.y = cvtpk(y[2], y[3]); *((v2u*)brow + lane + 64 * j) = w; }
+}
+
+__device__ __forceinline__ void ln_row_h(const bf16* hrow, const float* g, const float* bta, float* orow, int lane) {
+    asm volatile("" : "+v"(lane));
+    typedef _Float16 h4 __attribute__((ext_vector_type(4)));
+    f32x4 v[4]; float s = 0.f;
+#pragma unroll
+    for (int j = 0; j < 4; ++j) { const h4 h = *((const h4*)hrow + lane + 64 * j); v[j] = (f32x4){(float)h[0], (float)h[1], (float)h[2], (float)h[3]}; s += (v[j][0] + v[j][1]) + (v[j][2] + v[j][3]); }
+    const float mean = wave_sum(s) * (1.f / D); float s2 = 0.f;
+#pragma unroll
+    for (int j = 0; j < 4; ++j) { v[j] = v[j] - mean; s2 += (v[j][0] * v[j][0] + v[j][1] * v[j][1]) + (v[j][2] * v[j][2] + v[j][3] * v[j][3]); }
+    const float rstd = 1.0f / sqrtf(wave_sum(s2) * (1.f / D) + 1e-5f);
+#pragma unroll
+    for (int j = 0; j < 4; ++j) { const f32x4 gg = *((const f32x4*)g + lane + 64 * j), bb = *((const f32x4*)bta + lane + 64 * j);
+        *((f32x4*)orow + lane + 64 * j) = v[j] * rstd * gg + bb; }
 }
 
 __global__ void __launch_bounds__(NWAVES * 64, 2) fwd_megakernel(Args args) {
@@ -558,15 +593,15 @@
         for (int it = gw; it < IL * DEPTH; it += NGW) {
             const int l = it / IL; int r = it % IL;
             unsigned char* wl = ws + WS_W + (size_t)l * WL_STRIDE;
-            if (r < I1) { transpose_item(args.in[7] + (size_t)l * D * 2 * FF, D, 2 * FF, 1, (l > 0) ? args.in[11] + (size_t)((l - 1) * 3 + 2) * D : nullptr, (bf16*)(wl + W1_OFF), scr, r, lane); continue; } r -= I1;
-            if (r < I2) { transpose_item(args.in[8] + (size_t)l * FF * D, FF, D, 0, nullptr, (bf16*)(wl + W2_OFF), scr, r, lane); continue; } r -= I2;
-            if (r < I3) { transpose_item(args.in[2] + (size_t)l * D * NIN, D, NIN, 2, args.in[11] + (size_t)(l * 3) * D, (bf16*)(wl + WIN_OFF), scr, r, lane); continue; } r -= I3;
-            if (r < I4) { transpose_item(args.in[3] + (size_t)l * D * D, D, D, 0, nullptr, (bf16*)(wl + WO_OFF), scr, r, lane); continue; } r -= I4;
-            if (r < I1) { transpose_item(args.in[9] + (size_t)l * D * 2 * FF, D, 2 * FF, 1, args.in[11] + (size_t)(l * 3 + 1) * D, (bf16*)(wl + W3_OFF), scr, r, lane); continue; } r -= I1;
-            transpose_item(args.in[10] + (size_t)l * FF * D, FF, D, 0, nullptr, (bf16*)(wl + W4_OFF), scr, r, lane);
+            if (r < I1) { transpose_item<true>(args.in[7] + (size_t)l * D * 2 * FF, D, 2 * FF, 1, (l > 0) ? args.in[11] + (size_t)((l - 1) * 3 + 2) * D : nullptr, (bf16*)(wl + W1_OFF), scr, r, lane); continue; } r -= I1;
+            if (r < I2) { transpose_item<false>(args.in[8] + (size_t)l * FF * D, FF, D, 0, nullptr, (bf16*)(wl + W2_OFF), scr, r, lane); continue; } r -= I2;
+            if (r < I3) { transpose_item<true>(args.in[2] + (size_t)l * D * NIN, D, NIN, 2, args.in[11] + (size_t)(l * 3) * D, (bf16*)(wl + WIN_OFF), scr, r, lane); continue; } r -= I3;
+            if (r < I4) { transpose_item<false>(args.in[3] + (size_t)l * D * D, D, D, 0, nullptr, (bf16*)(wl + WO_OFF), scr, r, lane); continue; } r -= I4;
+            if (r < I1) { transpose_item<true>(args.in[9] + (size_t)l * D * 2 * FF, D, 2 * FF, 1, args.in[11] + (size_t)(l * 3 + 1) * D, (bf16*)(wl + W3_OFF), scr, r, lane); continue; } r -= I1;
+            transpose_item<false>(args.in[10] + (size_t)l * FF * D, FF, D, 0, nullptr, (bf16*)(wl + W4_OFF), scr, r, lane);
         }
         const size_t gt = (size_t)vcu * (NWAVES * 64) + tid, GT = (size_t)G * NWAVES * 64;
-        for (size_t i = gt; i < (size_t)M * D / 4; i += GT) { const f32x4 v = *((const f32x4*)x_in + i); v2u w; w.x = cvtpk(v[0], v[1]); w.y = cvtpk(v[2], v[3]); *((v2u*)XB + i) = w; }
+        for (size_t i = gt; i < (size_t)M * D / 4; i += GT) { const f32x4 v = *((const f32x4*)x_in + i); v2u w; w.x = pg8::cvtpk_h(v[0], v[1]); w.y = pg8::cvtpk_h(v[2], v[3]); *((v2u*)XB + i) = w; }
         for (size_t i = gt; i < (size_t)M * 32; i += GT) { const int row = (int)(i >> 5), k = (int)(i & 31); float c, s; sincos_f32angle((float)positions[row] * args.inv[k], c, s);
             ROPE[(size_t)row * 64 + k] = c; ROPE[(size_t)row * 64 + 32 + k] = s; }
         for (size_t i = gt; i < (size_t)M * 2; i += GT) ST[i] = 0.f;
@@ -585,7 +620,7 @@
                 float c1 = 0.f, b1 = 0.f;
 #pragma unroll 16
                 for (int k = wave * 128; k < wave * 128 + 128; ++k) { const float w = W[(size_t)k * N + sc]; const float gw = gk[k] * w;
-                    c1 += __uint_as_float(cvtpk(gw, 0.f) << 16); b1 += bk[k] * w; }
+                    c1 += (float)(_Float16)gw; b1 += bk[k] * w; }
                 red[(wave * 64 + lane) * 2] = c1; red[(wave * 64 + lane) * 2 + 1] = b1;
                 __syncthreads();
                 if (wave == 0) { float cc = 0.f, bb = 0.f;
@@ -598,7 +633,7 @@
     }
     GSYNC();
 
-#define ZERO_ST(buf_) do { int t_ = tid; asm volatile("" : "+v"(t_)); float* z_ = ST + (size_t)(buf_) * M * 2; for (int i_ = vcu * (NWAVES * 64) + t_; i_ < M * 2; i_ += G * NWAVES * 64) z_[i_] = 0.f; } while (0)
+#define ZERO_ST(buf_) do { int t_ = tid; asm volatile("" : "+v"(t_)); float* z_ = ST + (size_t)(buf_) * M * 2; for (int i_ = vcu * (NWAVES * 64) + t_; i_ < M * 2; i_ += G * NWAVES * 64) { z_[i_] = 0.f; asm volatile("" : "+v"(i_)); } } while (0)
     for (int l = 0; l < DEPTH; ++l) {
         unsigned char* wl = ws + WS_W + (size_t)l * WL_STRIDE;
         const float* lng = args.in[11]; const float* lnb = args.in[12];
@@ -610,7 +645,7 @@
         GSYNC();
         { const int k = 3 * l;
           pg8::Gemm g{HB, (const bf16*)(wl + W2_OFF), M, D, FF}; pg8::StaticOrder S; S.init(M, D, G, bx);
-          pg8::EpiRes E{(k == 0) ? x_in : (const float*)out, out, XB, (k == 0) ? nullptr : ST + (size_t)((k - 1) & 1) * M * 2, lng + (size_t)(k > 0 ? k - 1 : 0) * D, lnb + (size_t)(k > 0 ? k - 1 : 0) * D, ST + (size_t)(k & 1) * M * 2, ALPHA, 0.5f};
+          pg8::EpiRes E{x_in, XB, (k == 0) ? nullptr : ST + (size_t)((k - 1) & 1) * M * 2, lng + (size_t)(k > 0 ? k - 1 : 0) * D, lnb + (size_t)(k > 0 ? k - 1 : 0) * D, ST + (size_t)(k & 1) * M * 2, ALPHA, 0.5f};
           pg8::gemm_phase<pg8::EpiRes, pg8::StaticOrder, true, true>(lds, g, S, E); }
         GSYNC();
         { const int k = 3 * l + 1; ZERO_ST(k & 1);
@@ -633,7 +668,7 @@
         GSYNC();
         { const int k = 3 * l + 1;
           pg8::Gemm g{YM, (const bf16*)(wl + WO_OFF), M, D, D}; pg8::StaticOrder S; S.init(M, D, G, bx);
-          pg8::EpiRes E{out, out, XB, ST + (size_t)((k - 1) & 1) * M * 2, lng + (size_t)(k - 1) * D, lnb + (size_t)(k - 1) * D, ST + (size_t)(k & 1) * M * 2, ALPHA, 1.0f};
+          pg8::EpiRes E{x_in, XB, ST + (size_t)((k - 1) & 1) * M * 2, lng + (size_t)(k - 1) * D, lnb + (size_t)(k - 1) * D, ST + (size_t)(k & 1) * M * 2, ALPHA, 1.0f};
           pg8::gemm_phase<pg8::EpiRes, pg8::StaticOrder, true, true>(lds, g, S, E); }
         GSYNC();
         { const int k = 3 * l + 2; ZERO_ST(k & 1);
@@ -644,11 +679,11 @@
         GSYNC();
         { const int k = 3 * l + 2;
           pg8::Gemm g{HB, (const bf16*)(wl + W4_OFF), M, D, FF}; pg8::StaticOrder S; S.init(M, D, G, bx);
-          pg8::EpiRes E{out, out, XB, ST + (size_t)((k - 1) & 1) * M * 2, lng + (size_t)(k - 1) * D, lnb + (size_t)(k - 1) * D, ST + (size_t)(k & 1) * M * 2, ALPHA, 0.5f};
+          pg8::EpiRes E{x_in, XB, ST + (size_t)((k - 1) & 1) * M * 2, lng + (size_t)(k - 1) * D, lnb + (size_t)(k - 1) * D, ST + (size_t)(k & 1) * M * 2, ALPHA, 0.5f};
           pg8::gemm_phase<pg8::EpiRes, pg8::StaticOrder, true, true>(lds, g, S, E); }
         GSYNC();
     }
-    for (int m = gw; m < M; m += NGW) ln_row(out + (size_t)m * D, args.in[11] + (size_t)11 * D, args.in[12] + (size_t)11 * D, out + (size_t)m * D, XB + (size_t)m * D, lane);
+    for (int m = gw; m < M; m += NGW) ln_row_h(XB + (size_t)m * D, args.in[11] + (size_t)11 * D, args.in[12] + (size_t)11 * D, out + (size_t)m * D, lane);
 }
 
 extern "C" void kernel_launch(void* const* d_in, const int* in_sizes, int n_in, void* d_out, int out_size, void* d_ws, size_t ws_size, hipStream_t stream) {
```

New measurement: 15.99 ms. -4.2%, faster.
